# Performance work log

Measured on AMD Instinct MI355X. Metric: run time of the kernel, lower is better.

## Reference

```python
"""One inference step of a hybrid diffusion / flow-matching backbone (DEPTH interleaved layers).

Layer l uses token mixer (l mod 3):
  0 = global grouped-query attention, per-head q/k RMSNorm, 2-D axial rotary positions,
      swept in 128-query blocks;
  1 = windowed grouped-query attention (each latent token sees the latent tokens within
      +-128 positions) with a learned per-head sink logit, banded 128-query blocks;
  2 = 2-D neighbourhood attention over the latent grid (min(8, ROWS) x 16 clamped window,
      neighbours gathered per query block) with a learned per-head 2-D relative bias.
Every branch is widened with a SiLU gate path that multiplies the attention output before
the output projection (no separate channel mixer). Sandwich RMSNorm; adaLN shift / scale /
gate from SiLU(cond) through a per-layer linear map. Context tokens are an un-noised prefix
through the same weights: modulated by c_ctx, no position, they read only context tokens;
latent tokens read their latent keys plus ALL context keys in one softmax.

Inputs
  x_prompt (BATCH, SEQ, D_MODEL)            context tokens of new requests
  x_sample (DEC_BATCH, DEC_SEQ, D_MODEL)    noisy latent tokens (grid rows = DEC_SEQ // GRID_W)
  cache_k  (DEC_BATCH, DEPTH, PAST_LEN, N_KV_HEADS, HEAD_DIM)   cached context keys
  cache_v  (DEC_BATCH, DEPTH, PAST_LEN, N_KV_HEADS, HEAD_DIM)   cached context values
  c        (DEC_BATCH, D_MODEL)             conditioning vector of the latent requests
  weights  c_ctx, w_mod, b_mod, norm_pre, norm_post, w_in, q_norm, k_norm, w_out,
           sink_logit, na_rel_bias
Output tuple
  (y_prompt    (BATCH, SEQ, D_MODEL),
   y_sample    (DEC_BATCH, DEC_SEQ, D_MODEL),
   new_cache_k (BATCH, DEPTH, SEQ, N_KV_HEADS, HEAD_DIM),
   new_cache_v (BATCH, DEPTH, SEQ, N_KV_HEADS, HEAD_DIM))
"""
import jax, jax.numpy as jnp
from jax import lax

D_MODEL = 1024
BATCH = 16
SEQ = 256
DEPTH = 4
DEC_BATCH = 8
DEC_SEQ = 4096
PAST_LEN = 256

GRID_W = 64
N_MIXERS = 3
N_HEADS = 16
N_KV_HEADS = 4
HEAD_DIM = 64
GROUP = N_HEADS // N_KV_HEADS
ATTN_WIDTH = N_HEADS * HEAD_DIM
KV_WIDTH = N_KV_HEADS * HEAD_DIM
IN_WIDTH = 2 * ATTN_WIDTH + 2 * KV_WIDTH
Q_BLOCK = 128
WINDOW = 128
NA_MAX_ROWS = 8
NA_COLS = 16
ROPE_BASE = 10000.0
ROPE_PAIRS = HEAD_DIM // 4
EPS = 1e-6
NEG_INF = -1e30
N_B_LAYERS = (DEPTH + 1) // N_MIXERS
N_C_LAYERS = DEPTH // N_MIXERS


def rms_norm(x, g):
    xf = x.astype(jnp.float32)
    y = xf * lax.rsqrt(jnp.mean(xf * xf, axis=-1, keepdims=True) + EPS)
    return (y * g.astype(jnp.float32)).astype(x.dtype)


def rope_tables(n):
    t = jnp.arange(n, dtype=jnp.int32)
    row = (t // GRID_W).astype(jnp.float32)
    col = (t % GRID_W).astype(jnp.float32)
    inv = ROPE_BASE ** (-jnp.arange(ROPE_PAIRS, dtype=jnp.float32) / ROPE_PAIRS)
    ang = jnp.concatenate([row[:, None] * inv, col[:, None] * inv], axis=-1)
    return jnp.cos(ang), jnp.sin(ang)


def apply_rope(x, cos, sin):
    half = HEAD_DIM // 2
    xf = x.astype(jnp.float32)
    x1, x2 = xf[..., :half], xf[..., half:]
    c_, s_ = cos[None, :, None, :], sin[None, :, None, :]
    return jnp.concatenate([x1 * c_ - x2 * s_, x2 * c_ + x1 * s_], axis=-1).astype(x.dtype)


def modulation(cond, w_mod_l, b_mod_l):
    m = jax.nn.silu(cond) @ w_mod_l + b_mod_l
    return jnp.split(m, 3, axis=-1)


def project(u, w_in_l, q_g, k_g):
    b_, t_ = u.shape[:2]
    p = u @ w_in_l
    q, k, v, z = jnp.split(p, [ATTN_WIDTH, ATTN_WIDTH + KV_WIDTH, ATTN_WIDTH + 2 * KV_WIDTH], axis=-1)
    q = rms_norm(q.reshape(b_, t_, N_HEADS, HEAD_DIM), q_g)
    k = rms_norm(k.reshape(b_, t_, N_KV_HEADS, HEAD_DIM), k_g)
    v = v.reshape(b_, t_, N_KV_HEADS, HEAD_DIM)
    return q, k, v, z


def softmax_with_sink(s, sink):
    if sink is None:
        return jax.nn.softmax(s, axis=-1)
    sk = sink.astype(jnp.float32)[None, :, :, None, None]
    m = jnp.maximum(jnp.max(s, axis=-1, keepdims=True), sk)
    p = jnp.exp(s - m)
    return p / (jnp.sum(p, axis=-1, keepdims=True) + jnp.exp(sk - m))


def to_blocks(q):
    b_, t_ = q.shape[:2]
    return q.reshape(b_, t_ // Q_BLOCK, Q_BLOCK, N_KV_HEADS, GROUP, HEAD_DIM).transpose(1, 0, 2, 3, 4, 5)


def from_blocks(o):
    nb, b_ = o.shape[:2]
    return o.transpose(1, 0, 2, 3, 4, 5).reshape(b_, nb * Q_BLOCK, ATTN_WIDTH)


def dense_attention(q, k, v, sink):
    scale = HEAD_DIM ** -0.5

    def block(qb):
        s = jnp.einsum('bqhgd,bkhd->bhgqk', qb * scale, k, preferred_element_type=jnp.float32)
        p = softmax_with_sink(s, sink).astype(v.dtype)
        return jnp.einsum('bhgqk,bkhd->bqhgd', p, v)

    return from_blocks(lax.map(block, to_blocks(q)))


def window_attention(q, k, v, k_ctx, v_ctx, sink):
    scale = HEAD_DIM ** -0.5
    n = q.shape[1]
    pad = ((0, 0), (WINDOW, WINDOW), (0, 0), (0, 0))
    kp, vp = jnp.pad(k, pad), jnp.pad(v, pad)
    band = Q_BLOCK + 2 * WINDOW
    kofs = jnp.arange(band) - WINDOW
    rel = kofs[None, :] - jnp.arange(Q_BLOCK)[:, None]

    def block(args):
        b, qb = args
        start = b * Q_BLOCK
        kb = lax.dynamic_slice_in_dim(kp, start, band, axis=1)
        vb = lax.dynamic_slice_in_dim(vp, start, band, axis=1)
        kpos = start + kofs
        valid = (jnp.abs(rel) <= WINDOW) & ((kpos >= 0) & (kpos < n))[None, :]
        qs = qb * scale
        s_loc = jnp.einsum('bqhgd,bkhd->bhgqk', qs, kb, preferred_element_type=jnp.float32)
        s_loc = jnp.where(valid, s_loc, NEG_INF)
        s_ctx = jnp.einsum('bqhgd,bkhd->bhgqk', qs, k_ctx, preferred_element_type=jnp.float32)
        p = softmax_with_sink(jnp.concatenate([s_loc, s_ctx], axis=-1), sink).astype(v.dtype)
        return (jnp.einsum('bhgqk,bkhd->bqhgd', p[..., :band], vb)
                + jnp.einsum('bhgqk,bkhd->bqhgd', p[..., band:], v_ctx))

    nb = n // Q_BLOCK
    return from_blocks(lax.map(block, (jnp.arange(nb), to_blocks(q))))


def neighborhood_attention(q, k, v, k_ctx, v_ctx, bias_table):
    scale = HEAD_DIM ** -0.5
    n = q.shape[1]
    rows = n // GRID_W
    wr = min(NA_MAX_ROWS, rows)
    wc = NA_COLS
    n_nb = wr * wc
    kr = jnp.arange(wr)
    kc = jnp.arange(wc)
    bias_h = bias_table.reshape(N_KV_HEADS, GROUP, 2 * NA_MAX_ROWS - 1, 2 * NA_COLS - 1)

    def block(args):
        b, qb = args
        t = b * Q_BLOCK + jnp.arange(Q_BLOCK)
        r, c_ = t // GRID_W, t % GRID_W
        rs = jnp.clip(r - wr // 2, 0, rows - wr)
        cs = jnp.clip(c_ - wc // 2, 0, GRID_W - wc)
        key_r = jnp.broadcast_to(rs[:, None, None] + kr[None, :, None], (Q_BLOCK, wr, wc))
        key_c = jnp.broadcast_to(cs[:, None, None] + kc[None, None, :], (Q_BLOCK, wr, wc))
        idx = (key_r * GRID_W + key_c).reshape(Q_BLOCK, n_nb)
        dr = (key_r - r[:, None, None] + NA_MAX_ROWS - 1).reshape(Q_BLOCK, n_nb)
        dc = (key_c - c_[:, None, None] + NA_COLS - 1).reshape(Q_BLOCK, n_nb)
        bias = bias_h[:, :, dr, dc].astype(jnp.float32)
        kb = jnp.take(k, idx, axis=1)
        vb = jnp.take(v, idx, axis=1)
        qs = qb * scale
        s_loc = jnp.einsum('bqhgd,bqkhd->bhgqk', qs, kb, preferred_element_type=jnp.float32) + bias[None]
        s_ctx = jnp.einsum('bqhgd,bkhd->bhgqk', qs, k_ctx, preferred_element_type=jnp.float32)
        p = jax.nn.softmax(jnp.concatenate([s_loc, s_ctx], axis=-1), axis=-1).astype(v.dtype)
        return (jnp.einsum('bhgqk,bqkhd->bqhgd', p[..., :n_nb], vb)
                + jnp.einsum('bhgqk,bkhd->bqhgd', p[..., n_nb:], v_ctx))

    nb = n // Q_BLOCK
    return from_blocks(lax.map(block, (jnp.arange(nb), to_blocks(q))))


def branch_out(o, z, w_out_l):
    return (o * jax.nn.silu(z)) @ w_out_l


def setup_inputs(seed: int = 0) -> dict:
    key = jax.random.key(seed)
    ks = jax.random.split(key, 17)
    f32 = jnp.float32
    nrm = lambda k_, shape: jax.random.normal(k_, shape, dtype=f32)
    return {
        'x_prompt': nrm(ks[0], (BATCH, SEQ, D_MODEL)),
        'x_sample': nrm(ks[1], (DEC_BATCH, DEC_SEQ, D_MODEL)),
        'cache_k': nrm(ks[2], (DEC_BATCH, DEPTH, PAST_LEN, N_KV_HEADS, HEAD_DIM)),
        'cache_v': nrm(ks[3], (DEC_BATCH, DEPTH, PAST_LEN, N_KV_HEADS, HEAD_DIM)),
        'c': nrm(ks[4], (DEC_BATCH, D_MODEL)),
        'c_ctx': nrm(ks[5], (D_MODEL,)),
        'w_mod': nrm(ks[6], (DEPTH, D_MODEL, 3 * D_MODEL)) * (0.5 * D_MODEL ** -0.5),
        'b_mod': nrm(ks[7], (DEPTH, 3 * D_MODEL)) * 0.02,
        'norm_pre': 1.0 + 0.05 * nrm(ks[8], (DEPTH, D_MODEL)),
        'norm_post': 1.0 + 0.05 * nrm(ks[9], (DEPTH, D_MODEL)),
        'w_in': nrm(ks[10], (DEPTH, D_MODEL, IN_WIDTH)) * D_MODEL ** -0.5,
        'q_norm': 1.0 + 0.05 * nrm(ks[11], (DEPTH, HEAD_DIM)),
        'k_norm': 1.0 + 0.05 * nrm(ks[12], (DEPTH, HEAD_DIM)),
        'w_out': nrm(ks[13], (DEPTH, ATTN_WIDTH, D_MODEL)) * ATTN_WIDTH ** -0.5,
        'sink_logit': 0.5 * nrm(ks[14], (N_B_LAYERS, N_HEADS)),
        'na_rel_bias': 0.1 * nrm(ks[15], (N_C_LAYERS, N_HEADS, 2 * NA_MAX_ROWS - 1, 2 * NA_COLS - 1)),
    }


def reference(x_prompt, x_sample, cache_k, cache_v, c, c_ctx, w_mod, b_mod, norm_pre, norm_post,
              w_in, q_norm, k_norm, w_out, sink_logit, na_rel_bias):
    n_lat = x_sample.shape[1]
    cos, sin = rope_tables(n_lat)
    h_ctx, h_lat = x_prompt, x_sample
    new_k, new_v = [], []
    for l in range(DEPTH):
        kind = l % N_MIXERS
        sink = sink_logit[l // N_MIXERS].reshape(N_KV_HEADS, GROUP) if kind == 1 else None

        shift, scl, gate = modulation(c_ctx, w_mod[l], b_mod[l])
        u = rms_norm(h_ctx, norm_pre[l]) * (1 + scl) + shift
        q, k, v, z = project(u, w_in[l], q_norm[l], k_norm[l])
        new_k.append(k)
        new_v.append(v)
        o = dense_attention(q, k, v, sink)
        h_ctx = h_ctx + gate * rms_norm(branch_out(o, z, w_out[l]), norm_post[l])

        shift, scl, gate = modulation(c, w_mod[l], b_mod[l])
        u = rms_norm(h_lat, norm_pre[l]) * (1 + scl[:, None, :]) + shift[:, None, :]
        q, k, v, z = project(u, w_in[l], q_norm[l], k_norm[l])
        k_ctx, v_ctx = cache_k[:, l], cache_v[:, l]
        if kind == 0:
            q, k = apply_rope(q, cos, sin), apply_rope(k, cos, sin)
            o = dense_attention(q, jnp.concatenate([k, k_ctx], axis=1),
                                jnp.concatenate([v, v_ctx], axis=1), None)
        elif kind == 1:
            q, k = apply_rope(q, cos, sin), apply_rope(k, cos, sin)
            o = window_attention(q, k, v, k_ctx, v_ctx, sink)
        else:
            o = neighborhood_attention(q, k, v, k_ctx, v_ctx, na_rel_bias[l // N_MIXERS])
        h_lat = h_lat + gate[:, None, :] * rms_norm(branch_out(o, z, w_out[l]), norm_post[l])

    new_cache_k = jnp.stack(new_k, axis=1)
    new_cache_v = jnp.stack(new_v, axis=1)
    return (h_ctx, h_lat, new_cache_k, new_cache_v)
```

## Files before the change

kernel.hip:

```cpp
#include <hip/hip_runtime.h>
#include <cstdio>
#include <cstdint>
__device__ __forceinline__ int opq_tid() { int t = threadIdx.x; asm volatile("" : "+v"(t)); return t; }
__device__ __forceinline__ int opq_s(int v) { asm volatile("" : "+s"(v)); return v; }
namespace pg8 {
#define PG8_LAS __attribute__((address_space(3)))
typedef unsigned short bf16_t;
typedef short bf16x8 __attribute__((ext_vector_type(8)));
typedef float f32x4 __attribute__((ext_vector_type(4)));
typedef unsigned u32x4 __attribute__((ext_vector_type(4)));
constexpr int BM = 256, BK = 64, HALF = 128, HTB = HALF * BK * 2  , STAGE_BYTES = 8 * HTB, NXCD = 8, WGM = 8;

__host__ __device__ __forceinline__ int lds_byte(int r, int c) { const int st = (r >> 4) * 2 + (c >> 5), rr = r & 15, cc = c & 31, ob = rr * 64 + cc * 2; return st * 1024 + (ob ^ (((ob >> 9) & 1) << 5)); }
__host__ __device__ __forceinline__ void stage_rc(int b, int& R, int& C) { const int st = b / 1024, sb = b % 1024, swz = sb ^ (((sb >> 9) & 1) << 5); R = (st >> 1) * 16 + swz / 64; C = (st & 1) * 32 + (swz % 64) / 2; }
__host__ __device__ __forceinline__ int perm32(int rho) { const int n = rho >> 4, i = rho & 15; return 8 * (i >> 2) + 4 * n + (i & 3); }

struct Unit { int pm, pn; };
struct Gemm { const bf16_t* A; const bf16_t* Bt; int M, N, K; };

struct StaticOrder {
    int nM, nN, nwg, G, c;
    __host__ __device__ void init(int M, int N, int G_, int c_) { nM = M / BM; nN = N / BM; nwg = nM * nN; G = G_; c = c_; }
    __host__ __device__ bool next(int i, Unit& u) const {
        const long L = (long)i * G + c; if (L >= nwg) return false;
        int wgid = (int)L; { const int q = nwg / NXCD, r = nwg % NXCD, xcd = wgid % NXCD, off = wgid / NXCD; wgid = (xcd < r ? xcd * (q + 1) : r * (q + 1) + (xcd - r) * q) + off; }
        const int nig = WGM * nN, gid = wgid / nig, fm = gid * WGM, gsz = (nM - fm) < WGM ? (nM - fm) : WGM;
        u.pm = fm + ((wgid % nig) % gsz); u.pn = (wgid % nig) / gsz; return true;
    }
    __device__ __forceinline__ void a_ready(const Unit&) const {}
    __device__ __forceinline__ void done(const Unit&) const {}
};

__device__ __forceinline__ unsigned cvt_pk_bf16(float lo, float hi) { unsigned r; asm volatile("v_cvt_pk_bf16_f32 %0, %1, %2" : "=v"(r) : "v"(lo), "v"(hi)); return r; }
typedef float f32x2 __attribute__((ext_vector_type(2)));
__device__ __forceinline__ f32x2 gelu_pk(f32x2 v) {
    const f32x2 av = __builtin_elementwise_abs(v), d = av * 0.2316418882f + 1.0f;
    f32x2 t; t.x = __builtin_amdgcn_rcpf(d.x); t.y = __builtin_amdgcn_rcpf(d.y);
    f32x2 q = t * 0.5307027145f + (-0.7265760135f); q = q * t + 0.7107068705f; q = q * t + (-0.142248368f); q = q * t + 0.127414796f; q = q * t;
    const f32x2 s = (v * v) * (-0.72134752044f);
    f32x2 e; e.x = __builtin_amdgcn_exp2f(s.x); e.y = __builtin_amdgcn_exp2f(s.y);
    const f32x2 m = v * (q * e), r = v - m;
    f32x2 o; o.x = v.x < 0.f ? m.x : r.x; o.y = v.y < 0.f ? m.y : r.y; return o;
}

template <int ACT  > struct EpiBf16 {
    static constexpr bool PERM = true, AFTER_DRAIN = false; static_assert(ACT == 0 || ACT == 1, "EpiBf16: ACT is 0 (none) or 1 (gelu_pk)");
    bf16_t* O; int ldc; const float* bias; int split_cols; size_t split_stride; float scale0;
    __device__ __forceinline__ void operator()(const f32x4 (&acc)[2][2][4][2], const Unit& u, int wr, int wc, int fr, int fq) const {
        const int row0 = u.pm * BM + wr * 64 + fr; int colt = u.pn * BM; bf16_t* base = O;
        float sc = 1.f; if (split_cols) { const int t = colt / split_cols; base += (size_t)t * split_stride; colt -= t * split_cols; if (t == 0) sc = scale0; }
        const int col0 = colt + wc * 32 + 8 * fq, bcol0 = u.pn * BM + wc * 32 + 8 * fq;
        f32x4 bv[2][2];
#pragma unroll
        for (int bj = 0; bj < 2; ++bj)
#pragma unroll
            for (int n = 0; n < 2; ++n) bv[bj][n] = bias ? *(const f32x4*)(bias + bcol0 + bj * HALF + 4 * n) : (f32x4){0.f, 0.f, 0.f, 0.f};
#pragma unroll
        for (int ai = 0; ai < 2; ++ai)
#pragma unroll
            for (int m = 0; m < 4; ++m) { bf16_t* rowp = base + (size_t)(row0 + ai * HALF + m * 16) * ldc + col0;
#pragma unroll
                for (int bj = 0; bj < 2; ++bj) { f32x4 v0 = acc[ai][bj][m][0] + bv[bj][0], v1 = acc[ai][bj][m][1] + bv[bj][1];
                    if (ACT == 1) { f32x2 a = gelu_pk((f32x2){v0[0], v0[1]}), b = gelu_pk((f32x2){v0[2], v0[3]}), c = gelu_pk((f32x2){v1[0], v1[1]}), d = gelu_pk((f32x2){v1[2], v1[3]});
                        v0 = (f32x4){a.x, a.y, b.x, b.y}; v1 = (f32x4){c.x, c.y, d.x, d.y}; }
                    v0 = v0 * sc; v1 = v1 * sc; u32x4 w; w.x = cvt_pk_bf16(v0[0], v0[1]); w.y = cvt_pk_bf16(v0[2], v0[3]); w.z = cvt_pk_bf16(v1[0], v1[1]); w.w = cvt_pk_bf16(v1[2], v1[3]);
                    *(u32x4*)(rowp + bj * HALF) = w; } }
    }
};
__device__ __forceinline__ float silu_f(float x) { return x * __builtin_amdgcn_rcpf(1.0f + __builtin_amdgcn_exp2f(-1.4426950408889634f * x)); }
__device__ __forceinline__ u32x4 pack8(const f32x4 a, const f32x4 b) { u32x4 w; w.x = cvt_pk_bf16(a[0], a[1]); w.y = cvt_pk_bf16(a[2], a[3]); w.z = cvt_pk_bf16(b[0], b[1]); w.w = cvt_pk_bf16(b[2], b[3]); return w; }
constexpr int MCTX = 4096, LROWS = 4352  ;
struct EpiIn {
    static constexpr bool PERM = true, AFTER_DRAIN = false;
    bf16_t *Q, *Z, *KL, *VL, *KC, *VC; float *outK, *outV;
    const float *qg, *kg, *rc, *rs; int rope, layer; float qscale;
    __device__ __forceinline__ void operator()(const f32x4 (&acc)[2][2][4][2], const Unit& u, int wr, int wc, int fr, int fq) const {
        const int pn = u.pn; const bool ctx = u.pm < (MCTX / BM);
        if (pn >= 6) {
#pragma unroll
            for (int ai = 0; ai < 2; ++ai)
#pragma unroll
                for (int m = 0; m < 4; ++m) { const int row = u.pm * BM + ai * HALF + wr * 64 + m * 16 + fr;
                    bf16_t* dst = Z + (size_t)row * 1024 + (pn - 6) * 256 + 64 * wc + 8 * fq;
#pragma unroll
                    for (int bj = 0; bj < 2; ++bj) { f32x4 a = acc[ai][bj][m][0], b = acc[ai][bj][m][1];
#pragma unroll
                        for (int e = 0; e < 4; ++e) { a[e] = silu_f(a[e]); b[e] = silu_f(b[e]); }
                        *(u32x4*)(dst + 32 * bj) = pack8(a, b); } }
        } else if (pn == 5) {
#pragma unroll
            for (int ai = 0; ai < 2; ++ai)
#pragma unroll
                for (int m = 0; m < 4; ++m) { const int row = u.pm * BM + ai * HALF + wr * 64 + m * 16 + fr; const int col = 64 * wc + 8 * fq;
                    if (ctx) { bf16_t* dst = VC + (size_t)row * 256 + col; float* od = outV + ((size_t)((row >> 8) * 4 + layer) * 256 + (row & 255)) * 256 + col;
#pragma unroll
                        for (int bj = 0; bj < 2; ++bj) { *(u32x4*)(dst + 32 * bj) = pack8(acc[ai][bj][m][0], acc[ai][bj][m][1]); *(f32x4*)(od + 32 * bj) = acc[ai][bj][m][0]; *(f32x4*)(od + 32 * bj + 4) = acc[ai][bj][m][1]; }
                    } else { const int ml = row - MCTX; bf16_t* dst = VL + ((size_t)(ml >> 12) * LROWS + 256 + (ml & 4095)) * 256 + col;
#pragma unroll
                        for (int bj = 0; bj < 2; ++bj) *(u32x4*)(dst + 32 * bj) = pack8(acc[ai][bj][m][0], acc[ai][bj][m][1]); } }
        } else {
            const bool isq = pn < 4; const float* gp = (isq ? qg : kg) + 8 * fq;
            const f32x4 g00 = *(const f32x4*)(gp), g01 = *(const f32x4*)(gp + 4), g10 = *(const f32x4*)(gp + 32), g11 = *(const f32x4*)(gp + 36);
            const float sc = isq ? qscale : 1.0f;
#pragma unroll
            for (int ai = 0; ai < 2; ++ai)
#pragma unroll
                for (int m = 0; m < 4; ++m) { const int row = u.pm * BM + ai * HALF + wr * 64 + m * 16 + fr;
                    f32x4 x00 = acc[ai][0][m][0], x01 = acc[ai][0][m][1], x10 = acc[ai][1][m][0], x11 = acc[ai][1][m][1];
                    float ss = 0.f;
#pragma unroll
                    for (int e = 0; e < 4; ++e) ss += x00[e] * x00[e] + x01[e] * x01[e] + x10[e] * x10[e] + x11[e] * x11[e];
                    ss += __shfl_xor(ss, 16); ss += __shfl_xor(ss, 32);
                    const float r = __builtin_amdgcn_rsqf(ss * (1.0f / 64.0f) + 1e-6f);
                    x00 = x00 * r * g00; x01 = x01 * r * g01; x10 = x10 * r * g10; x11 = x11 * r * g11;
                    if (!ctx && rope) { const int t = (row - MCTX) & 4095; const int pos = (fq < 2) ? (t >> 6) : (t & 63); const float* cp = rc + pos * 16 + 8 * (fq & 1); const float* sp = rs + pos * 16 + 8 * (fq & 1);
                        const f32x4 c0 = *(const f32x4*)cp, c1 = *(const f32x4*)(cp + 4), s0 = *(const f32x4*)sp, s1 = *(const f32x4*)(sp + 4);
                        const f32x4 a0 = x00 * c0 - x10 * s0, b0 = x10 * c0 + x00 * s0, a1 = x01 * c1 - x11 * s1, b1 = x11 * c1 + x01 * s1;
                        x00 = a0; x10 = b0; x01 = a1; x11 = b1; }
                    if (isq) { bf16_t* dst = Q + (size_t)row * 1024 + (4 * pn + wc) * 64 + 8 * fq;
                        *(u32x4*)(dst) = pack8(x00 * sc, x01 * sc); *(u32x4*)(dst + 32) = pack8(x10 * sc, x11 * sc);
                    } else if (ctx) { const int col = 64 * wc + 8 * fq; bf16_t* dst = KC + (size_t)row * 256 + col; float* od = outK + ((size_t)((row >> 8) * 4 + layer) * 256 + (row & 255)) * 256 + col;
                        *(u32x4*)(dst) = pack8(x00, x01); *(u32x4*)(dst + 32) = pack8(x10, x11);
                        *(f32x4*)(od) = x00; *(f32x4*)(od + 4) = x01; *(f32x4*)(od + 32) = x10; *(f32x4*)(od + 36) = x11;
                    } else { const int ml = row - MCTX; bf16_t* dst = KL + ((size_t)(ml >> 12) * LROWS + 256 + (ml & 4095)) * 256 + 64 * wc + 8 * fq;
                        *(u32x4*)(dst) = pack8(x00, x01); *(u32x4*)(dst + 32) = pack8(x10, x11); } }
        }
    }
};
struct EpiOut {
    static constexpr bool PERM = true, AFTER_DRAIN = false;
    bf16_t* Y; float* SSQ;
    __device__ __forceinline__ void operator()(const f32x4 (&acc)[2][2][4][2], const Unit& u, int wr, int wc, int fr, int fq) const {
#pragma unroll
        for (int ai = 0; ai < 2; ++ai)
#pragma unroll
            for (int m = 0; m < 4; ++m) { const int row = u.pm * BM + ai * HALF + wr * 64 + m * 16 + fr; bf16_t* dst = Y + (size_t)row * 1024 + u.pn * BM + 32 * wc + 8 * fq; float ss = 0.f;
#pragma unroll
                for (int bj = 0; bj < 2; ++bj) { const f32x4 a = acc[ai][bj][m][0], b = acc[ai][bj][m][1];
#pragma unroll
                    for (int e = 0; e < 4; ++e) ss += a[e] * a[e] + b[e] * b[e];
                    *(u32x4*)(dst + bj * HALF) = pack8(a, b); }
                ss += __shfl_xor(ss, 16); ss += __shfl_xor(ss, 32);
                if (fq == 0) SSQ[(size_t)row * 16 + u.pn * 4 + wc] = ss; }
    }
};

template <class Epi, class Sched, bool ALIGN_EPI = false, bool SP2 = false>
__device__ __forceinline__ void gemm_phase(PG8_LAS unsigned char* lds, const Gemm g, const Sched& S, const Epi& E) {
    const int tid = opq_tid(), wid = __builtin_amdgcn_readfirstlane(tid >> 6), lane = tid & 63, wr = wid >> 2, wc = wid & 3, fr = lane & 15, fq = lane >> 4;
    const int K = g.K, nt = K / BK;
    unsigned voffA[2], voffB[2];
#pragma unroll
    for (int i = 0; i < 2; ++i) { int R, C; stage_rc(tid * 16 + i * 8192, R, C); const int Rb = Epi::PERM ? ((R & ~31) + perm32(R & 31)) : R;
        voffA[i] = (unsigned)(R * K + C) * 2u; voffB[i] = (unsigned)(Rb * K + C) * 2u; }
    const size_t kstep = (size_t)(BK * 2);
    const size_t hstep = (size_t)HALF * K * 2;
    const size_t tstep = 2 * hstep;
    const unsigned ldsw = (unsigned)wid * 1024u;
    const int aoff = lds_byte(wr * 64 + fr, fq * 8), boff = lds_byte(wc * 32 + fr, fq * 8);
#define PG8_SA(b, h) (((b) * 2 + (h)) * HTB)
#define PG8_SB(b, h) ((4 + (b) * 2 + (h)) * HTB)
#define PG8_STAGE(bufoff, gbase, voff) do { _Pragma("unroll") for (int _i = 0; _i < 2; ++_i) \
        __builtin_amdgcn_global_load_lds((const unsigned*)((const char*)(gbase) + (voff)[_i]), (PG8_LAS unsigned*)(lds + (bufoff) + ldsw + _i * 8192), 16, 0, 0); } while (0)
#define PG8_LDA(dst, b, h) do { _Pragma("unroll") for (int m = 0; m < 4; ++m) _Pragma("unroll") for (int k = 0; k < 2; ++k) dst[m][k] = *(const PG8_LAS bf16x8*)(lds + PG8_SA(b, h) + aoff + m * 2048 + k * 1024); } while (0)
#define PG8_LDB(dst, b, h) do { _Pragma("unroll") for (int n = 0; n < 2; ++n) _Pragma("unroll") for (int k = 0; k < 2; ++k) dst[n][k] = *(const PG8_LAS bf16x8*)(lds + PG8_SB(b, h) + boff + n * 2048 + k * 1024); } while (0)
#define PG8_MMA(ai, bj, At, Bt) do { __builtin_amdgcn_s_setprio(1); _Pragma("unroll") for (int m = 0; m < 4; ++m) _Pragma("unroll") for (int n = 0; n < 2; ++n) _Pragma("unroll") for (int k = 0; k < 2; ++k) \
        acc[ai][bj][m][n] = __builtin_amdgcn_mfma_f32_16x16x32_bf16(Bt[n][k], At[m][k], acc[ai][bj][m][n], 0, 0, 0); __builtin_amdgcn_s_setprio(0); } while (0)
#define PG8_WAIT_V(n) asm volatile("s_waitcnt vmcnt(" #n ")" ::: "memory")
#define PG8_WAIT_L(n) asm volatile("s_waitcnt lgkmcnt(" #n ")" ::: "memory")
#define PG8_BAR __builtin_amdgcn_s_barrier()
#define PG8_SCHED __builtin_amdgcn_sched_barrier(0)
    Unit cur, nxt; int ui = 0;
    if (!S.next(0, cur)) return;
    f32x4 acc[2][2][4][2];
#pragma unroll
    for (int a = 0; a < 2; ++a)
#pragma unroll
        for (int b = 0; b < 2; ++b)
#pragma unroll
            for (int m = 0; m < 4; ++m)
#pragma unroll
                for (int n = 0; n < 2; ++n) acc[a][b][m][n] = (f32x4){0.f, 0.f, 0.f, 0.f};
    bf16x8 At[4][2], B0[2][2], B1[2][2];
    const char* cA = (const char*)g.A + (size_t)cur.pm * tstep; const char* cB = (const char*)g.Bt + (size_t)cur.pn * tstep;
    S.a_ready(cur);
    if constexpr (SP2) {
        PG8_STAGE(PG8_SB(0, 0), cB, voffB); PG8_STAGE(PG8_SB(0, 1), cB + hstep, voffB); PG8_STAGE(PG8_SA(0, 0), cA, voffA); PG8_STAGE(PG8_SA(0, 1), cA + hstep, voffA);
        if (wr == 1) PG8_BAR;
        PG8_WAIT_V(2); PG8_BAR;
        PG8_STAGE(PG8_SB(1, 0), cB + kstep, voffB); PG8_STAGE(PG8_SA(1, 0), cA + kstep, voffA); PG8_STAGE(PG8_SB(1, 1), cB + hstep + kstep, voffB);
        PG8_WAIT_V(6); PG8_BAR;
    } else {
        PG8_STAGE(PG8_SB(0, 0), cB, voffB); PG8_STAGE(PG8_SA(0, 0), cA, voffA); PG8_STAGE(PG8_SB(0, 1), cB + hstep, voffB); PG8_STAGE(PG8_SA(0, 1), cA + hstep, voffA);
        if (wr == 1) PG8_BAR;
        PG8_WAIT_V(4); PG8_BAR;
        PG8_STAGE(PG8_SB(1, 0), cB + kstep, voffB); PG8_STAGE(PG8_SA(1, 0), cA + kstep, voffA); PG8_STAGE(PG8_SB(1, 1), cB + hstep + kstep, voffB);
        PG8_WAIT_V(6); PG8_BAR;
    }
    for (;;) {
        const bool has_next = S.next(ui + 1, nxt);
        const char* nA = has_next ? (const char*)g.A + (size_t)nxt.pm * tstep : cA; const char* nB = has_next ? (const char*)g.Bt + (size_t)nxt.pn * tstep : cB;
        for (int t = 0; t < nt; t += 2) {
            const bool last = (t == nt - 2);
            const char* a1 = cA + (size_t)(t + 1) * kstep;
            const char* a2 = last ? nA : cA + (size_t)(t + 2) * kstep; const char* b2 = last ? nB : cB + (size_t)(t + 2) * kstep;
            const char* a3 = a2 + kstep; const char* b3 = b2 + kstep;
            if (last && has_next) S.a_ready(nxt);
            if constexpr (SP2) {
            PG8_LDB(B0, 0, 0); PG8_LDB(B1, 0, 1); PG8_SCHED; PG8_LDA(At, 0, 0); PG8_STAGE(PG8_SA(1, 1), a1 + hstep, voffA);
            PG8_WAIT_V(8); PG8_WAIT_L(0); PG8_BAR; PG8_MMA(0, 0, At, B0); PG8_MMA(0, 1, At, B1); PG8_BAR; PG8_SCHED;
            PG8_LDA(At, 0, 1); PG8_STAGE(PG8_SB(0, 0), b2, voffB); PG8_STAGE(PG8_SB(0, 1), b2 + hstep, voffB); PG8_STAGE(PG8_SA(0, 0), a2, voffA);
            PG8_WAIT_V(8); PG8_WAIT_L(0); PG8_BAR; PG8_MMA(1, 0, At, B0); PG8_MMA(1, 1, At, B1); PG8_BAR; PG8_SCHED;
            PG8_LDB(B0, 1, 0); PG8_LDB(B1, 1, 1); PG8_SCHED; PG8_LDA(At, 1, 0); PG8_STAGE(PG8_SA(0, 1), a2 + hstep, voffA);
            PG8_WAIT_V(8); PG8_WAIT_L(0); PG8_BAR; PG8_MMA(0, 0, At, B0); PG8_MMA(0, 1, At, B1); PG8_BAR; PG8_SCHED;
            PG8_LDA(At, 1, 1); PG8_STAGE(PG8_SB(1, 0), b3, voffB); PG8_STAGE(PG8_SB(1, 1), b3 + hstep, voffB); PG8_STAGE(PG8_SA(1, 0), a3, voffA);
            PG8_WAIT_V(8); PG8_WAIT_L(0); PG8_BAR; PG8_MMA(1, 0, At, B0); PG8_MMA(1, 1, At, B1); PG8_BAR; PG8_SCHED;
            } else {
            PG8_LDB(B0, 0, 0); PG8_SCHED; PG8_LDA(At, 0, 0); PG8_STAGE(PG8_SA(1, 1), a1 + hstep, voffA);
            PG8_WAIT_L(8); PG8_BAR; PG8_WAIT_L(0); PG8_MMA(0, 0, At, B0); PG8_BAR; PG8_SCHED;
            PG8_LDB(B1, 0, 1); PG8_STAGE(PG8_SB(0, 0), b2, voffB);
            PG8_BAR; PG8_WAIT_L(0); PG8_MMA(0, 1, At, B1); PG8_BAR;
            PG8_LDA(At, 0, 1); PG8_STAGE(PG8_SA(0, 0), a2, voffA);
            PG8_BAR; PG8_WAIT_L(0); PG8_MMA(1, 0, At, B0); PG8_BAR; PG8_SCHED;
            PG8_STAGE(PG8_SB(0, 1), b2 + hstep, voffB);
            PG8_WAIT_V(6); PG8_BAR; PG8_MMA(1, 1, At, B1); PG8_BAR;
            PG8_LDB(B0, 1, 0); PG8_SCHED; PG8_LDA(At, 1, 0); PG8_STAGE(PG8_SA(0, 1), a2 + hstep, voffA);
            PG8_WAIT_L(8); PG8_BAR; PG8_WAIT_L(0); PG8_MMA(0, 0, At, B0); PG8_BAR; PG8_SCHED;
            PG8_LDB(B1, 1, 1); PG8_STAGE(PG8_SB(1, 0), b3, voffB);
            PG8_BAR; PG8_WAIT_L(0); PG8_MMA(0, 1, At, B1); PG8_BAR;
            PG8_LDA(At, 1, 1); PG8_STAGE(PG8_SA(1, 0), a3, voffA);
            PG8_BAR; PG8_WAIT_L(0); PG8_MMA(1, 0, At, B0); PG8_BAR; PG8_SCHED;
            PG8_STAGE(PG8_SB(1, 1), b3 + hstep, voffB);
            PG8_WAIT_V(6); PG8_BAR; PG8_MMA(1, 1, At, B1); PG8_BAR;
            }
        }
        if constexpr (ALIGN_EPI) { if (wr == 0) PG8_BAR; }
        if constexpr (!Epi::AFTER_DRAIN) { E(acc, cur, wr, wc, fr, fq); S.done(cur); }
        if (!has_next) break;
#pragma unroll
        for (int a = 0; a < 2; ++a)
#pragma unroll
            for (int b = 0; b < 2; ++b)
#pragma unroll
                for (int m = 0; m < 4; ++m)
#pragma unroll
                    for (int n = 0; n < 2; ++n) acc[a][b][m][n] = (f32x4){0.f, 0.f, 0.f, 0.f};
        cur = nxt; cA = nA; cB = nB; ++ui;
        if constexpr (ALIGN_EPI) { if (wr == 1) PG8_BAR; }
    }
    PG8_WAIT_V(0);
    if constexpr (!ALIGN_EPI) { if (wr == 0) PG8_BAR; }
    PG8_BAR;
    if constexpr (Epi::AFTER_DRAIN) { E.fused(acc, cur, wr, wc, fr, fq, lds, wid, lane); S.done(cur); }
#undef PG8_SA
#undef PG8_SB
#undef PG8_STAGE
#undef PG8_LDA
#undef PG8_LDB
#undef PG8_MMA
#undef PG8_WAIT_V
#undef PG8_WAIT_L
#undef PG8_BAR
#undef PG8_SCHED
}
}

#ifndef PG8_SP2
#define PG8_SP2 true
#endif
#ifndef PG8_ALIGN
#define PG8_ALIGN true
#endif
#include <hip/hip_bf16.h>
#include <cmath>
namespace attn_body {
using bf16=__hip_bfloat16;
using bf16x8=__attribute__((ext_vector_type(8)))short;
using s16x4=__attribute__((ext_vector_type(4)))short;
using f32x16=__attribute__((ext_vector_type(16)))float;
using u32x4=__attribute__((ext_vector_type(4)))unsigned;
constexpr int NHEAD=16,D=64,DM=NHEAD*D,KP=256;
constexpr int NW=8,QBLK=32,QB=QBLK*NW,KVBLK=64;
constexpr int ATTN_PITCH=DM, ATTN_UNIT_ROWS=QB;
__device__ __forceinline__ int crow(int r,int hi){return (r&3)+8*(r>>2)+4*hi;}
#define SBAR() __builtin_amdgcn_sched_barrier(0)
constexpr int NSLOT=3, SLOTB=8192;
constexpr int LDS_K=0, LDS_V=NSLOT*SLOTB, LDS_WS=2*NSLOT*SLOTB, LDS_OST=LDS_WS+NW*64*4, LDS_BIAS=LDS_OST+NW*4096, LDS_BYTES=LDS_BIAS+2048;
constexpr float C2=0.125f*1.4426950408889634f;
__device__ __forceinline__ void glds16(const void*gsrc,unsigned lds_dst){unsigned keep;
  asm volatile("s_mov_b32 %0, m0\n\ts_mov_b32 m0, %2\n\ts_nop 0\n\tglobal_load_lds_dwordx4 %1, off\n\ts_mov_b32 m0, %0":"=&s"(keep):"v"(gsrc),"s"(lds_dst):"memory");}
__device__ __forceinline__ float max3f(float a,float b,float c){float r;asm("v_max3_f32 %0, %1, %2, %3":"=v"(r):"v"(a),"v"(b),"v"(c));return r;}
__device__ __forceinline__ float max2f(float a,float b){float r;asm("v_max_f32_e32 %0, %1, %2":"=v"(r):"v"(a),"v"(b));return r;}
__device__ __forceinline__ float fadd_s(float a,float b){float r;asm("v_add_f32_e32 %0, %1, %2":"=v"(r):"v"(a),"v"(b));return r;}
__device__ __forceinline__ float fsub_s(float a,float b){float r;asm("v_sub_f32_e32 %0, %1, %2":"=v"(r):"v"(a),"v"(b));return r;}
typedef float f32x2_t __attribute__((ext_vector_type(2))); typedef __bf16 bf16x2_t __attribute__((ext_vector_type(2)));
__device__ __forceinline__ unsigned cvtpk_s(float lo,float hi){f32x2_t v={lo,hi};bf16x2_t b=__builtin_convertvector(v,bf16x2_t);return __builtin_bit_cast(unsigned,b);}
#define WAIT_BAR(N) asm volatile("s_waitcnt vmcnt(" #N ") lgkmcnt(0)\n\ts_barrier":::"memory")

__device__ __forceinline__ void qkt(f32x16&p0,f32x16&p1,const char*Kslot,const bf16x8*qr,const f32x16&negm,int r32,int hi){
  const char*kb=Kslot+hi*1024+r32*16;
  #pragma unroll
  for(int d0=0;d0<4;++d0){
    const bf16x8 b0=*reinterpret_cast<const bf16x8*>(kb+d0*2048);
    const bf16x8 b1=*reinterpret_cast<const bf16x8*>(kb+d0*2048+512);
    if(d0==0){p0=__builtin_amdgcn_mfma_f32_32x32x16_bf16(b0,qr[0],negm,0,0,0);p1=__builtin_amdgcn_mfma_f32_32x32x16_bf16(b1,qr[0],negm,0,0,0);}
    else{p0=__builtin_amdgcn_mfma_f32_32x32x16_bf16(b0,qr[d0],p0,0,0,0);p1=__builtin_amdgcn_mfma_f32_32x32x16_bf16(b1,qr[d0],p1,0,0,0);}}
}
typedef __attribute__((address_space(3))) const char* lds_cptr;
typedef short v4i16_t __attribute__((ext_vector_type(4)));
__device__ __forceinline__ void kload8(bf16x8*kf,lds_cptr kp){
  kf[0]=*(const __attribute__((address_space(3))) bf16x8*)(kp);      kf[1]=*(const __attribute__((address_space(3))) bf16x8*)(kp+512);
  kf[2]=*(const __attribute__((address_space(3))) bf16x8*)(kp+2048); kf[3]=*(const __attribute__((address_space(3))) bf16x8*)(kp+2560);
  kf[4]=*(const __attribute__((address_space(3))) bf16x8*)(kp+4096); kf[5]=*(const __attribute__((address_space(3))) bf16x8*)(kp+4608);
  kf[6]=*(const __attribute__((address_space(3))) bf16x8*)(kp+6144); kf[7]=*(const __attribute__((address_space(3))) bf16x8*)(kp+6656);
}
__device__ __forceinline__ void kload2(bf16x8*kf,lds_cptr kp,int j){ kf[2*j]=*(const __attribute__((address_space(3))) bf16x8*)(kp+j*2048); kf[2*j+1]=*(const __attribute__((address_space(3))) bf16x8*)(kp+j*2048+512); }
__device__ __forceinline__ s16x4 vtr(lds_cptr p){ return __builtin_bit_cast(s16x4,__builtin_amdgcn_ds_read_tr16_b64_v4i16((__attribute__((address_space(3))) v4i16_t*)p)); }
__device__ __forceinline__ float rowmax(const f32x16&p0,const f32x16&p1){
  float a=max3f(p0[0],p0[1],p1[0]),b=max3f(p0[2],p0[3],p1[1]);a=max3f(a,p1[2],p1[3]);
  #pragma unroll
  for(int r=4;r<16;r+=4){a=max3f(a,p0[r],p0[r+1]);b=max3f(b,p0[r+2],p0[r+3]);a=max3f(a,p1[r],p1[r+1]);b=max3f(b,p1[r+2],p1[r+3]);}
  const float m=max2f(a,b);
  auto rr=__builtin_amdgcn_permlane32_swap(__float_as_uint(m),__float_as_uint(m),false,false);
  return max2f(__uint_as_float(rr[0]),__uint_as_float(rr[1]));
}
__device__ __forceinline__ void pv(f32x16*o,int vb,bf16x8 pa0,bf16x8 pa1,bf16x8 pa2,bf16x8 pa3){
  #pragma unroll
  for(int d0=0;d0<2;++d0){s16x4 lo[4],hi[4];
    #pragma unroll
    for(int ks=0;ks<4;++ks){
      asm volatile("ds_read_b64_tr_b16 %0,%1 offset:%c2":"=&v"(lo[ks]):"v"(vb),"i"(d0*4096+ks*1024):"memory");
      asm volatile("ds_read_b64_tr_b16 %0,%1 offset:%c2":"=&v"(hi[ks]):"v"(vb),"i"(d0*4096+ks*1024+512):"memory");}
    asm volatile("s_waitcnt lgkmcnt(0)":::"memory");SBAR();
    #define PK(k) (bf16x8){lo[k][0],lo[k][1],lo[k][2],lo[k][3],hi[k][0],hi[k][1],hi[k][2],hi[k][3]}
    o[d0]=__builtin_amdgcn_mfma_f32_32x32x16_bf16(pa0,PK(0),o[d0],0,0,0);
    o[d0]=__builtin_amdgcn_mfma_f32_32x32x16_bf16(pa1,PK(1),o[d0],0,0,0);
    o[d0]=__builtin_amdgcn_mfma_f32_32x32x16_bf16(pa2,PK(2),o[d0],0,0,0);
    o[d0]=__builtin_amdgcn_mfma_f32_32x32x16_bf16(pa3,PK(3),o[d0],0,0,0);
    #undef PK
  }
}


template<int MODE> __device__ __forceinline__ const f32x16& pick(const f32x16&c,const f32x16&negm){ if constexpr(MODE!=0) return c; else return negm; }
template<int MODE> __device__ __forceinline__ void cinit(f32x16&c0,f32x16&c1,const f32x16&negm,int t,int hi,int qpos,int ltok0,const __attribute__((address_space(3))) float*btab){
  c0=negm; c1=negm;
  if(t>=4){ const float NEG=-INFINITY;
    if constexpr(MODE==1){ const int d0=ltok0+64*(t-4)+4*hi-qpos+128;
      #pragma unroll
      for(int r=0;r<16;++r){ const int d=d0+(r&3)+8*(r>>2); if((unsigned)d>256u)c0[r]=NEG; if((unsigned)(d+32)>256u)c1[r]=NEG; } }
    else { const int rq=qpos>>6,cq=qpos&63; const int rs=min(max(rq-4,0),56),cs=min(max(cq-8,0),48); const int kr=(ltok0>>6)+(t-4);
      const bool rowok=(unsigned)(kr-rs)<8u; const int ib=(kr-rq+7)*31+15-cq;
      #pragma unroll
      for(int r=0;r<16;++r){ const int kc=4*hi+(r&3)+8*(r>>2);
        const bool ok0=rowok&&((unsigned)(kc-cs)<16u), ok1=rowok&&((unsigned)(kc+32-cs)<16u);
        const float b0=btab[ok0?ib+kc:0], b1=btab[ok1?ib+kc+32:0];
        c0[r]=ok0?(negm[r]+b0):NEG; c1[r]=ok1?(negm[r]+b1):NEG; } } }
}
#ifndef ATTN_STORE16
#define ATTN_STORE16(p,v) (*(u32x4*)(p)=(v))
#endif
template<int THRL,int MODE> __device__ __forceinline__ void attn_unit(const bf16*Qu,const bf16*__restrict__ Kh,const bf16*__restrict__ Vh,bf16*Ou,const bf16*Zu,const int NT,const int lrow,const int qtok0,const int ltok0,const float sink2,char*shm){
  const int tid=opq_tid(),lane=tid&63,r32=lane&31,hi=lane>>5; const int wid=__builtin_amdgcn_readfirstlane(tid>>6);
  const bf16*Qw=Qu+(long)(wid*QBLK)*DM;
  const unsigned lds0=(unsigned)(uintptr_t)shm;
  float*wsf=(float*)(shm+LDS_WS)+wid*64;
  const bf16*ksrc=Kh+(long)lane*KP+wid*8;
  const bf16*vsrc=Vh+(long)(16*(wid&3)+(lane>>2))*KP+(wid>>2)*32+(lane&3)*8;
  const unsigned kdst=lds0+LDS_K+wid*1024, vdst=lds0+LDS_V+wid*1024;
  #define TROW(t) (((t)<4)?64*(t):lrow+64*((t)-4))
  #define DMA_K(t,slot) glds16(ksrc+(long)TROW(t)*KP,(unsigned)__builtin_amdgcn_readfirstlane(kdst+(slot)))
  #define DMA_V(t,slot) glds16(vsrc+(long)TROW(t)*KP,(unsigned)__builtin_amdgcn_readfirstlane(vdst+(slot)))
  const int vb0=(int)(lds0+LDS_V)+((lane>>4)&1)*32+(lane&3)*8+(4*hi+((lane&15)>>2))*64;
  const char*Kbase=shm+LDS_K; bf16x8 kf[8];
  const lds_cptr shm3=(lds_cptr)shm; const lds_cptr kp0=shm3+LDS_K+hi*1024+r32*16; const lds_cptr vp0=shm3+LDS_V+((lane>>4)&1)*32+(lane&3)*8+(4*hi+((lane&15)>>2))*64;
  DMA_K(0,0);DMA_V(0,0);DMA_K(1,SLOTB);
  bf16x8 qr[4];
  #pragma unroll
  for(int d0=0;d0<4;++d0)qr[d0]=*reinterpret_cast<const bf16x8*>(&Qw[(long)r32*DM+d0*16+hi*8]);
  float mhat=0.f,l_reg=0.f;f32x16 o[2];o[0]=f32x16{};o[1]=f32x16{};f32x16 negm=f32x16{};asm volatile("":"+v"(negm));
  const int qpos=qtok0+wid*QBLK+r32; const __attribute__((address_space(3))) float* btab=(const __attribute__((address_space(3))) float*)((lds_cptr)shm+LDS_BIAS);
  bool resc=false;
  #define START(P0,P1) do{ const float rm=rowmax(P0,P1); resc=false; \
    { const float dl=rm; mhat=fadd_s(mhat,dl); \
      _Pragma("unroll") for(int r=0;r<16;++r){P0[r]=fsub_s(P0[r],dl);P1[r]=fsub_s(P1[r],dl);} \
      _Pragma("unroll") for(int r=0;r<16;++r)negm[r]=-mhat; asm volatile("":"+v"(negm)); } \
    _Pragma("unroll") for(int r=0;r<16;++r)P0[r]=__builtin_amdgcn_exp2f(P0[r]); }while(0)
  #define RESC() do{ if(resc){ asm volatile("s_waitcnt lgkmcnt(0)":::"memory"); \
      _Pragma("unroll") for(int d_=0;d_<2;++d_) _Pragma("unroll") for(int r=0;r<16;++r)o[d_][r]*=wsf[crow(r,hi)]; } }while(0)
  f32x16 pA0,pA1,pB0,pB1;
  int sl_prev=0,sl_cur=0,sl_next=SLOTB;
  #define ROT() do{sl_prev=sl_cur;sl_cur=sl_next;sl_next=(sl_next==(NSLOT-1)*SLOTB)?0:sl_next+SLOTB;}while(0)
  DMA_K(2,2*SLOTB);
  WAIT_BAR(3);
  qkt(pA0,pA1,Kbase,qr,negm,r32,hi);asm volatile("s_nop 15\n\ts_nop 7":"+v"(pA0),"+v"(pA1));
  START(pA0,pA1);
  _Pragma("unroll") for(int r=0;r<16;++r)pA1[r]=__builtin_amdgcn_exp2f(pA1[r]);
  WAIT_BAR(0);
  DMA_K(3,0);DMA_V(1,SLOTB);
  ROT();
  kload8(kf,kp0+sl_cur);
  WAIT_BAR(2);
  s16x4 vlo[8],vhi[8]; u32x4 pw0,pw1,pw2,pw3;
  #define PKW(P,B) cvtpk_s(P[B],P[B+1])
  #define PAF(k) __builtin_bit_cast(bf16x8,pw##k)
  #define VFR(i) (bf16x8){vlo[i][0],vlo[i][1],vlo[i][2],vlo[i][3],vhi[i][0],vhi[i][1],vhi[i][2],vhi[i][3]}
  #define PIN(x) asm volatile("":"+v"(x))
  #define MX3(a,b,c) __builtin_fmaxf(__builtin_fmaxf((a),(b)),(c))
  #define GAPA(MF,A0,A1,A2,A3,W0,W1,PW) do{ MF; sacc+=A0; sacc+=A1; sacc+=A2; sacc+=A3; PIN(sacc); W0; W1; PIN(PW); SBAR(); }while(0)
  #define EX(v) __builtin_amdgcn_exp2f(v)
  #define GAPB(MF,X,B) do{ MF; X[B]=EX(X[B]); X[B+1]=EX(X[B+1]); X[B+2]=EX(X[B+2]); X[B+3]=EX(X[B+3]); PIN(X); SBAR(); }while(0)
  #define VRD(i) do{ vlo[i]=vtr(vp_+(((i)>>2)*4096+((i)&3)*1024)); vhi[i]=vtr(vp_+(((i)>>2)*4096+((i)&3)*1024+512)); }while(0)
  #define KRD(G,j) do{ if(G){ kload2(kf,kp0+sl_next,j); SBAR(); } }while(0)
  #define STEP(C0,C1,P0,P1,t,GK,GV,GL) do{ if constexpr(MODE!=0){ cinit<MODE>(C0,C1,negm,(t),hi,qpos,ltok0,btab); } SBAR(); \
    const lds_cptr vp_=vp0+sl_prev; \
    VRD(0); SBAR(); float sacc=(P0[0]+P0[1]); \
    GAPA(C0=__builtin_amdgcn_mfma_f32_32x32x16_bf16(kf[0],qr[0],pick<MODE>(C0,negm),0,0,0), P0[2],P0[3],P0[4],P0[5],     pw0[0]=PKW(P0,0), pw0[1]=PKW(P0,2), pw0); \
    VRD(4); SBAR(); GAPA(C1=__builtin_amdgcn_mfma_f32_32x32x16_bf16(kf[1],qr[0],pick<MODE>(C1,negm),0,0,0), P0[6],P0[7],P0[8],P0[9],     pw0[2]=PKW(P0,4), pw0[3]=PKW(P0,6), pw0); \
    VRD(1); SBAR(); GAPA(C0=__builtin_amdgcn_mfma_f32_32x32x16_bf16(kf[2],qr[1],C0,0,0,0),   P0[10],P0[11],P0[12],P0[13], pw1[0]=PKW(P0,8), pw1[1]=PKW(P0,10), pw1); \
    VRD(5); SBAR(); GAPA(C1=__builtin_amdgcn_mfma_f32_32x32x16_bf16(kf[3],qr[1],C1,0,0,0),   P0[14],P0[15],P1[0],P1[1],   pw1[2]=PKW(P0,12),pw1[3]=PKW(P0,14), pw1); \
    VRD(2); SBAR(); GAPA(C0=__builtin_amdgcn_mfma_f32_32x32x16_bf16(kf[4],qr[2],C0,0,0,0),   P1[2],P1[3],P1[4],P1[5],     pw2[0]=PKW(P1,0), pw2[1]=PKW(P1,2), pw2); \
    VRD(6); SBAR(); GAPA(C1=__builtin_amdgcn_mfma_f32_32x32x16_bf16(kf[5],qr[2],C1,0,0,0),   P1[6],P1[7],P1[8],P1[9],     pw2[2]=PKW(P1,4), pw2[3]=PKW(P1,6), pw2); \
    VRD(3); SBAR(); GAPA(C0=__builtin_amdgcn_mfma_f32_32x32x16_bf16(kf[6],qr[3],C0,0,0,0),   P1[10],P1[11],P1[12],P1[13], pw3[0]=PKW(P1,8), pw3[1]=PKW(P1,10), pw3); \
    VRD(7); SBAR(); GAPA(C1=__builtin_amdgcn_mfma_f32_32x32x16_bf16(kf[7],qr[3],C1,0,0,0),   P1[14],P1[15],0.f,0.f,       pw3[2]=PKW(P1,12),pw3[3]=PKW(P1,14), pw3); \
    l_reg+=sacc; \
    if(GK){DMA_K((t)+3,sl_cur);} if(GV){DMA_V((t)+1,sl_next);} \
    { float a=MX3(C0[0],C0[1],C1[0]),b=MX3(C0[2],C0[3],C1[1]); a=MX3(a,C1[2],C1[3]); \
      _Pragma("unroll") for(int r=4;r<16;r+=4){a=MX3(a,C0[r],C0[r+1]);b=MX3(b,C0[r+2],C0[r+3]);a=MX3(a,C1[r],C1[r+1]);b=MX3(b,C1[r+2],C1[r+3]);} \
      float rm=__builtin_fmaxf(a,b); { auto rr=__builtin_amdgcn_permlane32_swap(__float_as_uint(rm),__float_as_uint(rm),false,false); rm=__builtin_fmaxf(__uint_as_float(rr[0]),__uint_as_float(rr[1])); } \
      resc=false; \
      if(__builtin_expect(__any(rm>(float)THRL),0)){ const float dl=__builtin_fmaxf(rm,0.f); mhat+=dl; \
        _Pragma("unroll") for(int r=0;r<16;++r){C0[r]-=dl;C1[r]-=dl;} \
        _Pragma("unroll") for(int r=0;r<16;++r)negm[r]=-mhat; asm volatile("":"+v"(negm)); \
        const float f=__builtin_amdgcn_exp2f(-dl); l_reg*=f; if(hi==0)wsf[r32]=f; resc=true; } } \
    SBAR(); \
    GAPB(o[0]=__builtin_amdgcn_mfma_f32_32x32x16_bf16(PAF(0),VFR(0),o[0],0,0,0), C0,0); \
    GAPB(o[1]=__builtin_amdgcn_mfma_f32_32x32x16_bf16(PAF(0),VFR(4),o[1],0,0,0), C0,4); \
    KRD(GL,0); GAPB(o[0]=__builtin_amdgcn_mfma_f32_32x32x16_bf16(PAF(1),VFR(1),o[0],0,0,0), C0,8); \
    KRD(GL,1); GAPB(o[1]=__builtin_amdgcn_mfma_f32_32x32x16_bf16(PAF(1),VFR(5),o[1],0,0,0), C0,12); \
    KRD(GL,2); GAPB(o[0]=__builtin_amdgcn_mfma_f32_32x32x16_bf16(PAF(2),VFR(2),o[0],0,0,0), C1,0); \
    KRD(GL,3); GAPB(o[1]=__builtin_amdgcn_mfma_f32_32x32x16_bf16(PAF(2),VFR(6),o[1],0,0,0), C1,4); \
    GAPB(o[0]=__builtin_amdgcn_mfma_f32_32x32x16_bf16(PAF(3),VFR(3),o[0],0,0,0), C1,8); \
    GAPB(o[1]=__builtin_amdgcn_mfma_f32_32x32x16_bf16(PAF(3),VFR(7),o[1],0,0,0), C1,12); \
    }while(0)
  int t=1;
  for(;t+5<NT;t+=2){
    STEP(pB0,pB1,pA0,pA1,t,true,true,true);     WAIT_BAR(2); RESC(); ROT();
    STEP(pA0,pA1,pB0,pB1,t+1,true,true,true);   WAIT_BAR(2); RESC(); ROT();
  }
  #define ENDW(tt) do{ if((tt)+3<NT){WAIT_BAR(2);} else if((tt)+2<NT){WAIT_BAR(1);} else {WAIT_BAR(0);} }while(0)
  for(;t+1<NT;t+=2){
    STEP(pB0,pB1,pA0,pA1,t,(t+3<NT),(t+1<NT),(t+1<NT));       ENDW(t);   RESC(); ROT();
    STEP(pA0,pA1,pB0,pB1,t+1,(t+4<NT),(t+2<NT),(t+2<NT));     ENDW(t+1); RESC(); ROT();
  }
  STEP(pB0,pB1,pA0,pA1,NT-1,false,false,false); RESC();
  { float sacc=pB0[0]+pB0[1]; _Pragma("unroll") for(int r=2;r<16;++r)sacc+=pB0[r]; _Pragma("unroll") for(int r=0;r<16;++r)sacc+=pB1[r]; l_reg+=sacc;
    pw0=(u32x4){PKW(pB0,0),PKW(pB0,2),PKW(pB0,4),PKW(pB0,6)};pw1=(u32x4){PKW(pB0,8),PKW(pB0,10),PKW(pB0,12),PKW(pB0,14)};pw2=(u32x4){PKW(pB1,0),PKW(pB1,2),PKW(pB1,4),PKW(pB1,6)};pw3=(u32x4){PKW(pB1,8),PKW(pB1,10),PKW(pB1,12),PKW(pB1,14)};
    SBAR(); pv(o,vb0+sl_cur,PAF(0),PAF(1),PAF(2),PAF(3)); }
  #undef PKW
  #undef PAF
  #undef VFR
  #undef PIN
  #undef MX3
  #undef GAPA
  #undef GAPB
  #undef EX
  #undef VRD
  #undef KRD
  #undef STEP
  #undef ENDW
  {auto rr=__builtin_amdgcn_permlane32_swap(__float_as_uint(l_reg),__float_as_uint(l_reg),false,false);l_reg=__uint_as_float(rr[0])+__uint_as_float(rr[1]);}
  l_reg+=__builtin_amdgcn_exp2f(sink2-mhat);
  if(hi==0)wsf[32+r32]=l_reg;asm volatile("s_waitcnt lgkmcnt(0)":::"memory");
  float rli[16];
  #pragma unroll
  for(int r=0;r<16;++r)rli[r]=__builtin_amdgcn_rcpf(wsf[32+crow(r,hi)]);
  bf16*Ow=Ou+(long)(wid*QBLK)*DM; const bf16*Zw=Zu+(long)(wid*QBLK)*DM;
  { bf16*stg=(bf16*)(shm+LDS_OST)+wid*2048;
    #pragma unroll
    for(int r=0;r<16;++r){const int orow=crow(r,hi);
      #pragma unroll
      for(int d0=0;d0<2;++d0)stg[orow*64+d0*32+r32]=__float2bfloat16(o[d0][r]*rli[r]);}
    asm volatile("s_waitcnt lgkmcnt(0)":::"memory");
    #pragma unroll
    for(int i=0;i<4;++i){const int row=i*8+(lane>>3),ch=lane&7; u32x4 v=*(const u32x4*)(stg+row*64+ch*8); const u32x4 z=*(const u32x4*)(Zw+(long)row*DM+ch*8);
      _Pragma("unroll") for(int e=0;e<4;++e){ const float lo=__uint_as_float(v[e]<<16)*__uint_as_float(z[e]<<16), hi2=__uint_as_float(v[e]&0xffff0000u)*__uint_as_float(z[e]&0xffff0000u); v[e]=cvtpk_s(lo,hi2); }
      ATTN_STORE16(Ow+(long)row*DM+ch*8,v);} }
  asm volatile("s_waitcnt lgkmcnt(0)\n\ts_barrier":::"memory");
  #undef DMA_K
  #undef DMA_V
  #undef TROW
  #undef START
  #undef RESC
  #undef ROT
}
constexpr int ATTN_LDS_BYTES=LDS_BYTES;
#undef SBAR
#undef WAIT_BAR
}
#include <hip/hip_cooperative_groups.h>
namespace cg = cooperative_groups;
#define GAS __attribute__((address_space(1)))
#define LAS __attribute__((address_space(3)))
typedef unsigned short bf16;
typedef unsigned v4u __attribute__((ext_vector_type(4)));
typedef unsigned v2u __attribute__((ext_vector_type(2)));
typedef float f32x4 __attribute__((ext_vector_type(4)));
#define LDS_WAIT() asm volatile("s_waitcnt lgkmcnt(0)" ::: "memory")
__device__ __forceinline__ unsigned f2bf(float f) { unsigned u = __builtin_bit_cast(unsigned, f); return (u + 0x7fffu + ((u >> 16) & 1u)) >> 16; }
__device__ __forceinline__ unsigned pk2(float lo, float hi) { return f2bf(lo) | (f2bf(hi) << 16); }

constexpr int NWAVES = 8;
constexpr int DM = 1024, NCTX = 4096, NLAT = 32768, MROWS = NCTX + NLAT, INW = 2560, DEPTH = 4, LROWS = 4352;
constexpr float EPS = 1e-6f, LOG2E = 1.4426950408889634f;
constexpr size_t MiB = 1u << 20;
constexpr size_t WS_ROPEC = 0, WS_ROPES = 4096, WS_BIAS2 = 8192, WS_SINK2 = 40960, WS_MOD = 65536;
constexpr size_t WS_WIN = 2 * MiB, WS_WOUT = 22 * MiB, WS_SSQ = 30 * MiB, WS_KC = 33 * MiB, WS_VC = 35 * MiB, WS_KL = 38 * MiB, WS_VL = 56 * MiB;
constexpr size_t WS_UY = 74 * MiB, WS_QO = 146 * MiB, WS_Z = 218 * MiB, WS_END = 290 * MiB;
constexpr int LDS_BYTES = 147456;
static_assert(attn_body::ATTN_LDS_BYTES <= 131072 && pg8::STAGE_BYTES <= 131072, "phase scratch");

__device__ __forceinline__ float wave_sum(float v) {
#pragma unroll
    for (int o = 1; o < 64; o <<= 1) v += __shfl_xor(v, o);
    return v;
}
template <bool PERMW>
__device__ __forceinline__ void p0_transpose_item(const float* W, int K, int N, bf16* WT, LAS float* scr, int item, int lane) {
    const int nblk = N / 32, kb = item / nblk, nb = item % nblk, k0 = 64 * kb, n0 = 32 * nb;
#pragma unroll 8
    for (int i = 0; i < 32; ++i) { const int kk = 2 * i + (lane >> 5); scr[kk * 33 + (lane & 31)] = W[(size_t)(k0 + kk) * N + n0 + (lane & 31)]; }
    LDS_WAIT(); asm volatile("" ::: "memory");
    int r0 = n0;
    if (PERMW) { const int a = n0 & 255; r0 = (n0 & ~255) + 128 * ((a >> 5) & 1) + 32 * (a >> 6); }
    const int c = lane & 7;
#pragma unroll
    for (int j = 0; j < 4; ++j) { const int n = (lane >> 3) + 8 * j; const LAS float* s = scr + (8 * c) * 33 + n;
        v4u o; o.x = pk2(s[0 * 33], s[1 * 33]); o.y = pk2(s[2 * 33], s[3 * 33]); o.z = pk2(s[4 * 33], s[5 * 33]); o.w = pk2(s[6 * 33], s[7 * 33]);
        *(v4u*)(WT + (size_t)(r0 + n) * K + k0 + 8 * c) = o; }
    LDS_WAIT(); asm volatile("" ::: "memory");
}

struct Args { const float* in[16]; float* out; unsigned char* ws; int ph_lo, ph_hi; };

__device__ __forceinline__ void phase_prologue(const Args& A, LAS unsigned char* lds) {
    const int tid = opq_tid(), lane = tid & 63, wave = __builtin_amdgcn_readfirstlane(tid >> 6), G = gridDim.x;
    unsigned char* ws = A.ws;
    const float *c = A.in[4], *c_ctx = A.in[5], *w_mod = A.in[6], *b_mod = A.in[7], *w_in = A.in[10], *w_out = A.in[13], *sink = A.in[14], *nab = A.in[15];
    {
        LAS float* scr = (LAS float*)(lds + wave * 16384);
        const int gw = blockIdx.x * NWAVES + wave, NGW = G * NWAVES;
        constexpr int I_IN = (DM / 64) * (INW / 32), I_OUT = (DM / 64) * (DM / 32), NITEMS = DEPTH * (I_IN + I_OUT);
        for (int it = gw; it < NITEMS; it += NGW) {
            if (it < DEPTH * I_IN) { const int l = it / I_IN, r = it % I_IN; p0_transpose_item<true>(w_in + (size_t)l * DM * INW, DM, INW, (bf16*)(ws + WS_WIN) + (size_t)l * INW * DM, scr, r, lane); }
            else { const int q = it - DEPTH * I_IN, l = q / I_OUT, r = q % I_OUT; p0_transpose_item<false>(w_out + (size_t)l * DM * DM, DM, DM, (bf16*)(ws + WS_WOUT) + (size_t)l * DM * DM, scr, r, lane); }
        }
    }
    __syncthreads();
    {
        LAS float* sc = (LAS float*)lds;
        LAS float* red = (LAS float*)(lds + 40960);
        for (int i = tid; i < 9 * 1024; i += NWAVES * 64) { const int j = i >> 10, k = i & 1023; const float v = (j == 0) ? c_ctx[k] : c[(j - 1) * 1024 + k]; sc[i] = v / (1.0f + __expf(-v)); }
        __syncthreads();
        float* MOD = (float*)(ws + WS_MOD);
        const int col = tid & 31, ks = tid >> 5;
        for (int un = blockIdx.x; un < DEPTH * 96; un += G) { const int l = un / 96, n0 = (un % 96) * 32;
            const float* wp = w_mod + ((size_t)l * DM + ks * 64) * 3072 + n0 + col;
            float acc[9];
#pragma unroll
            for (int j = 0; j < 9; ++j) acc[j] = 0.f;
            for (int k4 = 0; k4 < 64; k4 += 4) { const float w0 = wp[(size_t)(k4 + 0) * 3072], w1 = wp[(size_t)(k4 + 1) * 3072], w2 = wp[(size_t)(k4 + 2) * 3072], w3 = wp[(size_t)(k4 + 3) * 3072];
#pragma unroll
                for (int j = 0; j < 9; ++j) { const f32x4 s = *(const LAS f32x4*)(sc + j * 1024 + ks * 64 + k4); acc[j] += s[0] * w0 + s[1] * w1 + s[2] * w2 + s[3] * w3; } }
#pragma unroll
            for (int j = 0; j < 9; ++j) red[(ks * 9 + j) * 32 + col] = acc[j];
            __syncthreads();
            if (tid < 288) { const int j = tid >> 5; float s = b_mod[l * 3072 + n0 + col];
#pragma unroll
                for (int q = 0; q < 16; ++q) s += red[(q * 9 + j) * 32 + col];
                MOD[((size_t)l * 9 + j) * 3072 + n0 + col] = s; }
            __syncthreads();
        }
    }
    if (blockIdx.x == G - 1) {
        float* rc = (float*)(ws + WS_ROPEC); float* rs = (float*)(ws + WS_ROPES); float* b2 = (float*)(ws + WS_BIAS2); float* s2 = (float*)(ws + WS_SINK2);
        for (int i = tid; i < 1024; i += NWAVES * 64) { const int pos = i >> 4, p = i & 15; const float inv = powf(10000.0f, -(float)p / 16.0f); const float ang = (float)pos * inv; rc[i] = cosf(ang); rs[i] = sinf(ang); }
        for (int i = tid; i < 16 * 465; i += NWAVES * 64) b2[i] = nab[i] * LOG2E;
        if (tid < 16) s2[tid] = sink[tid] * LOG2E;
    }
}

__device__ __forceinline__ void phase_rows(const Args& A, int l) {
    const int tid = opq_tid(), lane = tid & 63, wave = __builtin_amdgcn_readfirstlane(tid >> 6), G = gridDim.x;
    unsigned char* ws = A.ws;
    const float* MOD = (const float*)(ws + WS_MOD);
    const float* norm_pre = A.in[8]; const float* norm_post = A.in[9];
    bf16* UY = (bf16*)(ws + WS_UY); const float* SSQ = (const float*)(ws + WS_SSQ);
    if (l < DEPTH) {
        const float* ck = A.in[2]; const float* cv = A.in[3]; bf16* KL = (bf16*)(ws + WS_KL); bf16* VL = (bf16*)(ws + WS_VL);
        for (int i = blockIdx.x * (NWAVES * 64) + tid; i < 8 * 256 * 64; i += G * NWAVES * 64) { const int b = i >> 14, r = i & 16383;
            const size_t src = ((size_t)(b * DEPTH + l) * 256 * 256) + (size_t)r * 4, dst = ((size_t)b * LROWS * 256) + (size_t)r * 4;
            const f32x4 k4 = *(const f32x4*)(ck + src), v4 = *(const f32x4*)(cv + src);
            v2u ko, vo; ko.x = pk2(k4[0], k4[1]); ko.y = pk2(k4[2], k4[3]); vo.x = pk2(v4[0], v4[1]); vo.y = pk2(v4[2], v4[3]);
            *(v2u*)(KL + dst) = ko; *(v2u*)(VL + dst) = vo; }
    }
    const int NGW = G * NWAVES, gw = blockIdx.x * NWAVES + wave, RPW = (MROWS + NGW - 1) / NGW;
    int cur = -1; f32x4 gg[4], gp[4], sh[4];
#pragma unroll
    for (int j = 0; j < 4; ++j) { gg[j] = (f32x4){0.f, 0.f, 0.f, 0.f}; gp[j] = gg[j]; sh[j] = gg[j]; }
    for (int i = 0; i < RPW; ++i) { const int row = gw * RPW + i; if (row >= MROWS) break;
        const int bidx = row < NCTX ? 0 : 1 + ((row - NCTX) >> 12);
        if (bidx != cur) { cur = bidx;
#pragma unroll
            for (int j = 0; j < 4; ++j) { const int cidx = lane * 4 + 256 * j;
                if (l > 0) { const f32x4 g = *(const f32x4*)(MOD + ((size_t)(l - 1) * 9 + bidx) * 3072 + 2048 + cidx), p = *(const f32x4*)(norm_post + (l - 1) * DM + cidx); gg[j] = g * p; }
                if (l < DEPTH) { const f32x4 s = *(const f32x4*)(MOD + ((size_t)l * 9 + bidx) * 3072 + 1024 + cidx), p = *(const f32x4*)(norm_pre + l * DM + cidx); gp[j] = p * (s + 1.0f); sh[j] = *(const f32x4*)(MOD + ((size_t)l * 9 + bidx) * 3072 + cidx); } } }
        const float* hsrc = (l <= 1) ? (row < NCTX ? A.in[0] + (size_t)row * DM : A.in[1] + (size_t)(row - NCTX) * DM) : A.out + (size_t)row * DM;
        f32x4 h[4];
#pragma unroll
        for (int j = 0; j < 4; ++j) h[j] = *(const f32x4*)(hsrc + lane * 4 + 256 * j);
        if (l > 0) { v2u y[4];
#pragma unroll
            for (int j = 0; j < 4; ++j) y[j] = *(const v2u*)(UY + (size_t)row * DM + lane * 4 + 256 * j);
            float s = lane < 16 ? SSQ[(size_t)row * 16 + lane] : 0.f; s = wave_sum(s);
            const float r = __builtin_amdgcn_rsqf(s * (1.0f / DM) + EPS);
#pragma unroll
            for (int j = 0; j < 4; ++j) { f32x4 yv; yv[0] = __uint_as_float(y[j].x << 16); yv[1] = __uint_as_float(y[j].x & 0xffff0000u); yv[2] = __uint_as_float(y[j].y << 16); yv[3] = __uint_as_float(y[j].y & 0xffff0000u);
                h[j] = h[j] + gg[j] * (yv * r); *(f32x4*)(A.out + (size_t)row * DM + lane * 4 + 256 * j) = h[j]; } }
        if (l < DEPTH) { float s2 = 0.f;
#pragma unroll
            for (int j = 0; j < 4; ++j) s2 += (h[j][0] * h[j][0] + h[j][1] * h[j][1]) + (h[j][2] * h[j][2] + h[j][3] * h[j][3]);
            s2 = wave_sum(s2); const float r2 = __builtin_amdgcn_rsqf(s2 * (1.0f / DM) + EPS);
#pragma unroll
            for (int j = 0; j < 4; ++j) { const f32x4 uv = h[j] * r2 * gp[j] + sh[j]; v2u o; o.x = pk2(uv[0], uv[1]); o.y = pk2(uv[2], uv[3]); *(v2u*)(UY + (size_t)row * DM + lane * 4 + 256 * j) = o; } }
    }
}

template <int MODE>
__device__ __forceinline__ void phase_attn(const Args& A, int l, char* lds) {
    using abf = attn_body::bf16;
    unsigned char* ws = A.ws; const int G = gridDim.x, bx = opq_s(blockIdx.x), tid = opq_tid();
    const abf* QO = (const abf*)(ws + WS_QO); const abf* Z = (const abf*)(ws + WS_Z);
    const abf* KL = (const abf*)(ws + WS_KL); const abf* VL = (const abf*)(ws + WS_VL); const abf* KC = (const abf*)(ws + WS_KC); const abf* VC = (const abf*)(ws + WS_VC);
    const float* sink2 = (const float*)(ws + WS_SINK2); const float* bias2 = (const float*)(ws + WS_BIAS2);
    for (int i = 0;; ++i) {
        int U;
        if (G == 256) { if (i >= 9) break; U = (i < 8) ? ((bx & 7) * 256 + i * 32 + (bx >> 3)) : 2048 + bx; }
        else { U = i * G + bx; if (U >= 2048 + 256) break; }
        if (U < 2048) { const int pair = U >> 6, b = pair >> 2, kvh = pair & 3, h = kvh * 4 + ((U >> 4) & 3), qb = U & 15, q0 = qb * 256;
            const size_t qoff = ((size_t)(NCTX + b * 4096 + q0)) * DM + h * 64; const size_t koff = (size_t)b * LROWS * 256 + kvh * 64;
            int NT, ltok0;
            if (MODE == 0) { NT = 68; ltok0 = 0; }
            else if (MODE == 1) { NT = 12; ltok0 = min(max(q0 - 128, 0), 4096 - 512); }
            else { NT = 16; ltok0 = 64 * min(max(4 * qb - 4, 0), 52);
                if (tid < 465) ((LAS float*)((LAS char*)lds + attn_body::LDS_BIAS))[tid] = bias2[h * 465 + tid]; }
            const float sk = (MODE == 1) ? sink2[h] : -INFINITY;
            attn_body::attn_unit<8, MODE>(QO + qoff, KL + koff, VL + koff, (abf*)(ws + WS_QO) + qoff, Z + qoff, NT, 256 + ltok0, q0, ltok0, sk, lds);
        } else { const int uc = U - 2048, bc = uc >> 4, h = uc & 15, kvh = h >> 2;
            const size_t qoff = ((size_t)bc * 256) * DM + h * 64; const size_t koff = (size_t)bc * 256 * 256 + kvh * 64;
            const float sk = (MODE == 1) ? sink2[h] : -INFINITY;
            attn_body::attn_unit<8, MODE>(QO + qoff, KC + koff, VC + koff, (abf*)(ws + WS_QO) + qoff, Z + qoff, 4, 0, 0, 0, sk, lds);
        }
    }
}

constexpr int N_PHASES = 18;
__global__ void __launch_bounds__(NWAVES * 64, 2) fwd_kernel(Args args) {
    extern __shared__ __attribute__((aligned(16))) unsigned char lds[];
    cg::grid_group grid = cg::this_grid();
    unsigned char* ws = args.ws;
    for (int ph = args.ph_lo; ph < args.ph_hi; ++ph) {
        if (ph == 0) phase_prologue(args, (LAS unsigned char*)lds);
        else if (ph == N_PHASES - 1) phase_rows(args, DEPTH);
        else { const int l = (ph - 1) >> 2, sub = (ph - 1) & 3;
            if (sub == 0) phase_rows(args, l);
            else if (sub == 1) {
                pg8::Gemm g{(const pg8::bf16_t*)(ws + WS_UY), (const pg8::bf16_t*)(ws + WS_WIN) + (size_t)l * INW * DM, MROWS, INW, DM};
                pg8::StaticOrder S; S.init(MROWS, INW, (int)gridDim.x, opq_s((int)blockIdx.x));
                pg8::EpiIn E{(pg8::bf16_t*)(ws + WS_QO), (pg8::bf16_t*)(ws + WS_Z), (pg8::bf16_t*)(ws + WS_KL), (pg8::bf16_t*)(ws + WS_VL), (pg8::bf16_t*)(ws + WS_KC), (pg8::bf16_t*)(ws + WS_VC),
                             args.out + (size_t)MROWS * DM, args.out + (size_t)MROWS * DM + (size_t)16 * DEPTH * 256 * 256,
                             args.in[11] + l * 64, args.in[12] + l * 64, (const float*)(ws + WS_ROPEC), (const float*)(ws + WS_ROPES), (l % 3) != 2, l, attn_body::C2};
                pg8::gemm_phase<pg8::EpiIn, pg8::StaticOrder, PG8_ALIGN, PG8_SP2>((PG8_LAS unsigned char*)lds, g, S, E);
            } else if (sub == 2) {
                const int kind = l % 3;
                if (kind == 0) phase_attn<0>(args, l, (char*)lds); else if (kind == 1) phase_attn<1>(args, l, (char*)lds); else phase_attn<2>(args, l, (char*)lds);
            } else {
                pg8::Gemm g{(const pg8::bf16_t*)(ws + WS_QO), (const pg8::bf16_t*)(ws + WS_WOUT) + (size_t)l * DM * DM, MROWS, DM, DM};
                pg8::StaticOrder S; S.init(MROWS, DM, (int)gridDim.x, opq_s((int)blockIdx.x));
                pg8::EpiOut E{(pg8::bf16_t*)(ws + WS_UY), (float*)(ws + WS_SSQ)};
                pg8::gemm_phase<pg8::EpiOut, pg8::StaticOrder, PG8_ALIGN, PG8_SP2>((PG8_LAS unsigned char*)lds, g, S, E);
            }
        }
        if (ph + 1 < args.ph_hi) grid.sync();
    }
}

#ifndef ONE_LAUNCH
#define ONE_LAUNCH 1
#endif
extern "C" void kernel_launch(void* const* d_in, const int* in_sizes, int n_in, void* d_out, int out_size, void* d_ws, size_t ws_size, hipStream_t stream) {
    static int grid = 0;
    if (grid == 0) {
        if (n_in != 16 || ws_size < WS_END) { fprintf(stderr, "kernel_launch: need 16 inputs and %zu bytes of workspace (got %d, %zu)\n", (size_t)WS_END, n_in, ws_size); grid = -1; return; }
        int dev = 0, cus = 0, per_cu = 0;
        (void)hipGetDevice(&dev); (void)hipDeviceGetAttribute(&cus, hipDeviceAttributeMultiprocessorCount, dev);
        if (hipFuncSetAttribute((const void*)fwd_kernel, hipFuncAttributeMaxDynamicSharedMemorySize, LDS_BYTES) != hipSuccess) { fprintf(stderr, "kernel_launch: hipFuncSetAttribute failed\n"); grid = -1; return; }
        if (hipOccupancyMaxActiveBlocksPerMultiprocessor(&per_cu, (const void*)fwd_kernel, NWAVES * 64, LDS_BYTES) != hipSuccess || per_cu < 1) { fprintf(stderr, "kernel_launch: occupancy query says %d\n", per_cu); per_cu = 1; }
        (void)hipGetLastError();
        grid = cus * per_cu;
    }
    if (grid < 0) return;
    Args a{};
    for (int i = 0; i < 16; ++i) a.in[i] = (const float*)d_in[i];
    a.out = (float*)d_out; a.ws = (unsigned char*)d_ws;
#if ONE_LAUNCH
    a.ph_lo = 0; a.ph_hi = N_PHASES;
    void* kargs[] = {&a};
    hipError_t e = hipLaunchCooperativeKernel((const void*)fwd_kernel, dim3(grid), dim3(NWAVES * 64), kargs, LDS_BYTES, stream);
    if (e != hipSuccess) fprintf(stderr, "cooperative launch failed: %s (grid %d)\n", hipGetErrorString(e), grid);
#else
    for (int ph = 0; ph < N_PHASES; ++ph) { a.ph_lo = ph; a.ph_hi = ph + 1; hipLaunchKernelGGL(fwd_kernel, dim3(grid), dim3(NWAVES * 64), LDS_BYTES, stream, a); }
#endif
}
```

Baseline: 3.668 ms.

## Fix softmax reference max, custom grid barrier, and swap attention/out-proj buffers

Attention now uses a fixed, precomputed per-layer upper bound on the logits as the softmax reference max, computed in the prologue from the q/k RMSNorm weights and the bias maximum. This removes the online row-max and rescale work from the attention inner loop, at the risk of exp underflow or precision loss if the bound is loose. The sink term is added to the denominator only in the windowed mode. Cooperative grid.sync is replaced by a hand-written atomic-counter barrier that needs a memset before launch. Attention output and out-projection buffers are swapped between UY and QO, thread ids come from mbcnt, and a PROBE_REP phase-repeat timing hook is added.

After: 3.393 ms. -7.5%, faster.

```diff
diff --git a/kernel.hip b/kernel.hip
--- a/kernel.hip
+++ b/kernel.hip
@@ -1,7 +1,7 @@
 #include <hip/hip_runtime.h>
 #include <cstdio>
 #include <cstdint>
-__device__ __forceinline__ int opq_tid() { int t = threadIdx.x; asm volatile("" : "+v"(t)); return t; }
+__device__ __forceinline__ int opq_tid(int wave_s) { int l; asm volatile("v_mbcnt_lo_u32_b32 %0, -1, 0\n\tv_mbcnt_hi_u32_b32 %0, -1, %0" : "=v"(l)); return wave_s * 64 + l; }
 __device__ __forceinline__ int opq_s(int v) { asm volatile("" : "+s"(v)); return v; }
 namespace pg8 {
 #define PG8_LAS __attribute__((address_space(3)))
@@ -146,8 +146,8 @@
 };
 
 template <class Epi, class Sched, bool ALIGN_EPI = false, bool SP2 = false>
-__device__ __forceinline__ void gemm_phase(PG8_LAS unsigned char* lds, const Gemm g, const Sched& S, const Epi& E) {
-    const int tid = opq_tid(), wid = __builtin_amdgcn_readfirstlane(tid >> 6), lane = tid & 63, wr = wid >> 2, wc = wid & 3, fr = lane & 15, fq = lane >> 4;
+__device__ __forceinline__ void gemm_phase(PG8_LAS unsigned char* lds, const Gemm g, const Sched& S, const Epi& E, const int wave_s) {
+    const int tid = opq_tid(wave_s), wid = __builtin_amdgcn_readfirstlane(tid >> 6), lane = tid & 63, wr = wid >> 2, wc = wid & 3, fr = lane & 15, fq = lane >> 4;
     const int K = g.K, nt = K / BK;
     unsigned voffA[2], voffB[2];
 #pragma unroll
@@ -273,6 +273,9 @@
 #endif
 #include <hip/hip_bf16.h>
 #include <cmath>
+#ifndef ATTN_FIXREF
+#define ATTN_FIXREF 1
+#endif
 namespace attn_body {
 using bf16=__hip_bfloat16;
 using bf16x8=__attribute__((ext_vector_type(8)))short;
@@ -360,8 +363,8 @@
 #ifndef ATTN_STORE16
 #define ATTN_STORE16(p,v) (*(u32x4*)(p)=(v))
 #endif
-template<int THRL,int MODE> __device__ __forceinline__ void attn_unit(const bf16*Qu,const bf16*__restrict__ Kh,const bf16*__restrict__ Vh,bf16*Ou,const bf16*Zu,const int NT,const int lrow,const int qtok0,const int ltok0,const float sink2,char*shm){
-  const int tid=opq_tid(),lane=tid&63,r32=lane&31,hi=lane>>5; const int wid=__builtin_amdgcn_readfirstlane(tid>>6);
+template<int THRL,int MODE> __device__ __forceinline__ void attn_unit(const bf16*Qu,const bf16*__restrict__ Kh,const bf16*__restrict__ Vh,bf16*Ou,const bf16*Zu,const int NT,const int lrow,const int qtok0,const int ltok0,const float sink2,const float mref,char*shm,const int wave_s){
+  const int tid=opq_tid(wave_s),lane=tid&63,r32=lane&31,hi=lane>>5; const int wid=__builtin_amdgcn_readfirstlane(tid>>6);
   const bf16*Qw=Qu+(long)(wid*QBLK)*DM;
   const unsigned lds0=(unsigned)(uintptr_t)shm;
   float*wsf=(float*)(shm+LDS_WS)+wid*64;
@@ -378,15 +381,16 @@
   bf16x8 qr[4];
   #pragma unroll
   for(int d0=0;d0<4;++d0)qr[d0]=*reinterpret_cast<const bf16x8*>(&Qw[(long)r32*DM+d0*16+hi*8]);
-  float mhat=0.f,l_reg=0.f;f32x16 o[2];o[0]=f32x16{};o[1]=f32x16{};f32x16 negm=f32x16{};asm volatile("":"+v"(negm));
+  constexpr bool FIXR=(ATTN_FIXREF!=0);
+  float mhat=FIXR?mref:0.f,l_reg=0.f;f32x16 o[2];o[0]=f32x16{};o[1]=f32x16{};f32x16 negm; _Pragma("unroll") for(int r=0;r<16;++r)negm[r]=-mhat; asm volatile("":"+v"(negm));
   const int qpos=qtok0+wid*QBLK+r32; const __attribute__((address_space(3))) float* btab=(const __attribute__((address_space(3))) float*)((lds_cptr)shm+LDS_BIAS);
   bool resc=false;
-  #define START(P0,P1) do{ const float rm=rowmax(P0,P1); resc=false; \
-    { const float dl=rm; mhat=fadd_s(mhat,dl); \
+  #define START(P0,P1) do{ if constexpr(!FIXR) { const float rm=rowmax(P0,P1); resc=false; \
+      const float dl=rm; mhat=fadd_s(mhat,dl); \
       _Pragma("unroll") for(int r=0;r<16;++r){P0[r]=fsub_s(P0[r],dl);P1[r]=fsub_s(P1[r],dl);} \
       _Pragma("unroll") for(int r=0;r<16;++r)negm[r]=-mhat; asm volatile("":"+v"(negm)); } \
     _Pragma("unroll") for(int r=0;r<16;++r)P0[r]=__builtin_amdgcn_exp2f(P0[r]); }while(0)
-  #define RESC() do{ if(resc){ asm volatile("s_waitcnt lgkmcnt(0)":::"memory"); \
+  #define RESC() do{ if(!FIXR && resc){ asm volatile("s_waitcnt lgkmcnt(0)":::"memory"); \
       _Pragma("unroll") for(int d_=0;d_<2;++d_) _Pragma("unroll") for(int r=0;r<16;++r)o[d_][r]*=wsf[crow(r,hi)]; } }while(0)
   f32x16 pA0,pA1,pB0,pB1;
   int sl_prev=0,sl_cur=0,sl_next=SLOTB;
@@ -425,7 +429,7 @@
     VRD(7); SBAR(); GAPA(C1=__builtin_amdgcn_mfma_f32_32x32x16_bf16(kf[7],qr[3],C1,0,0,0),   P1[14],P1[15],0.f,0.f,       pw3[2]=PKW(P1,12),pw3[3]=PKW(P1,14), pw3); \
     l_reg+=sacc; \
     if(GK){DMA_K((t)+3,sl_cur);} if(GV){DMA_V((t)+1,sl_next);} \
-    { float a=MX3(C0[0],C0[1],C1[0]),b=MX3(C0[2],C0[3],C1[1]); a=MX3(a,C1[2],C1[3]); \
+    if constexpr(!FIXR) { float a=MX3(C0[0],C0[1],C1[0]),b=MX3(C0[2],C0[3],C1[1]); a=MX3(a,C1[2],C1[3]); \
       _Pragma("unroll") for(int r=4;r<16;r+=4){a=MX3(a,C0[r],C0[r+1]);b=MX3(b,C0[r+2],C0[r+3]);a=MX3(a,C1[r],C1[r+1]);b=MX3(b,C1[r+2],C1[r+3]);} \
       float rm=__builtin_fmaxf(a,b); { auto rr=__builtin_amdgcn_permlane32_swap(__float_as_uint(rm),__float_as_uint(rm),false,false); rm=__builtin_fmaxf(__uint_as_float(rr[0]),__uint_as_float(rr[1])); } \
       resc=false; \
@@ -470,7 +474,7 @@
   #undef STEP
   #undef ENDW
   {auto rr=__builtin_amdgcn_permlane32_swap(__float_as_uint(l_reg),__float_as_uint(l_reg),false,false);l_reg=__uint_as_float(rr[0])+__uint_as_float(rr[1]);}
-  l_reg+=__builtin_amdgcn_exp2f(sink2-mhat);
+  if constexpr(MODE==1) l_reg+=__builtin_amdgcn_exp2f(sink2-mhat);
   if(hi==0)wsf[32+r32]=l_reg;asm volatile("s_waitcnt lgkmcnt(0)":::"memory");
   float rli[16];
   #pragma unroll
@@ -514,7 +518,7 @@
 constexpr int DM = 1024, NCTX = 4096, NLAT = 32768, MROWS = NCTX + NLAT, INW = 2560, DEPTH = 4, LROWS = 4352;
 constexpr float EPS = 1e-6f, LOG2E = 1.4426950408889634f;
 constexpr size_t MiB = 1u << 20;
-constexpr size_t WS_ROPEC = 0, WS_ROPES = 4096, WS_BIAS2 = 8192, WS_SINK2 = 40960, WS_MOD = 65536;
+constexpr size_t WS_ROPEC = 0, WS_ROPES = 4096, WS_BIAS2 = 8192, WS_SINK2 = 40960, WS_MREF = 41984, WS_BAR = 49152, WS_MOD = 65536;
 constexpr size_t WS_WIN = 2 * MiB, WS_WOUT = 22 * MiB, WS_SSQ = 30 * MiB, WS_KC = 33 * MiB, WS_VC = 35 * MiB, WS_KL = 38 * MiB, WS_VL = 56 * MiB;
 constexpr size_t WS_UY = 74 * MiB, WS_QO = 146 * MiB, WS_Z = 218 * MiB, WS_END = 290 * MiB;
 constexpr int LDS_BYTES = 147456;
@@ -543,8 +547,8 @@
 
 struct Args { const float* in[16]; float* out; unsigned char* ws; int ph_lo, ph_hi; };
 
-__device__ __forceinline__ void phase_prologue(const Args& A, LAS unsigned char* lds) {
-    const int tid = opq_tid(), lane = tid & 63, wave = __builtin_amdgcn_readfirstlane(tid >> 6), G = gridDim.x;
+__device__ __forceinline__ void phase_prologue(const Args& A, LAS unsigned char* lds, const int wave_s) {
+    const int tid = opq_tid(wave_s), lane = tid & 63, wave = __builtin_amdgcn_readfirstlane(tid >> 6), G = gridDim.x;
     unsigned char* ws = A.ws;
     const float *c = A.in[4], *c_ctx = A.in[5], *w_mod = A.in[6], *b_mod = A.in[7], *w_in = A.in[10], *w_out = A.in[13], *sink = A.in[14], *nab = A.in[15];
     {
@@ -587,15 +591,23 @@
         for (int i = tid; i < 1024; i += NWAVES * 64) { const int pos = i >> 4, p = i & 15; const float inv = powf(10000.0f, -(float)p / 16.0f); const float ang = (float)pos * inv; rc[i] = cosf(ang); rs[i] = sinf(ang); }
         for (int i = tid; i < 16 * 465; i += NWAVES * 64) b2[i] = nab[i] * LOG2E;
         if (tid < 16) s2[tid] = sink[tid] * LOG2E;
-    }
-}
-
-__device__ __forceinline__ void phase_rows(const Args& A, int l) {
-    const int tid = opq_tid(), lane = tid & 63, wave = __builtin_amdgcn_readfirstlane(tid >> 6), G = gridDim.x;
+        if (wave == 0) {
+            float bm = 0.f; for (int i = lane; i < 16 * 465; i += 64) bm = fmaxf(bm, nab[i] * LOG2E);
+#pragma unroll
+            for (int o = 1; o < 64; o <<= 1) bm = fmaxf(bm, __shfl_xor(bm, o));
+            for (int l = 0; l < DEPTH; ++l) { float mq = fabsf(A.in[11][l * 64 + lane]), mk = fabsf(A.in[12][l * 64 + lane]);
+#pragma unroll
+                for (int o = 1; o < 64; o <<= 1) { mq = fmaxf(mq, __shfl_xor(mq, o)); mk = fmaxf(mk, __shfl_xor(mk, o)); }
+                if (lane == 0) ((float*)(ws + WS_MREF))[l] = 8.0f * LOG2E * mq * mk * 1.01f + 0.05f + ((l % 3) == 2 ? bm : 0.f); } }
+    }
+}
+
+__device__ __forceinline__ void phase_rows(const Args& A, int l, const int wave_s) {
+    const int tid = opq_tid(wave_s), lane = tid & 63, wave = __builtin_amdgcn_readfirstlane(tid >> 6), G = gridDim.x;
     unsigned char* ws = A.ws;
     const float* MOD = (const float*)(ws + WS_MOD);
     const float* norm_pre = A.in[8]; const float* norm_post = A.in[9];
-    bf16* UY = (bf16*)(ws + WS_UY); const float* SSQ = (const float*)(ws + WS_SSQ);
+    bf16* UY = (bf16*)(ws + WS_UY); const bf16* YB = (const bf16*)(ws + WS_QO); const float* SSQ = (const float*)(ws + WS_SSQ);
     if (l < DEPTH) {
         const float* ck = A.in[2]; const float* cv = A.in[3]; bf16* KL = (bf16*)(ws + WS_KL); bf16* VL = (bf16*)(ws + WS_VL);
         for (int i = blockIdx.x * (NWAVES * 64) + tid; i < 8 * 256 * 64; i += G * NWAVES * 64) { const int b = i >> 14, r = i & 16383;
@@ -621,7 +633,7 @@
         for (int j = 0; j < 4; ++j) h[j] = *(const f32x4*)(hsrc + lane * 4 + 256 * j);
         if (l > 0) { v2u y[4];
 #pragma unroll
-            for (int j = 0; j < 4; ++j) y[j] = *(const v2u*)(UY + (size_t)row * DM + lane * 4 + 256 * j);
+            for (int j = 0; j < 4; ++j) y[j] = *(const v2u*)(YB + (size_t)row * DM + lane * 4 + 256 * j);
             float s = lane < 16 ? SSQ[(size_t)row * 16 + lane] : 0.f; s = wave_sum(s);
             const float r = __builtin_amdgcn_rsqf(s * (1.0f / DM) + EPS);
 #pragma unroll
@@ -637,12 +649,12 @@
 }
 
 template <int MODE>
-__device__ __forceinline__ void phase_attn(const Args& A, int l, char* lds) {
+__device__ __forceinline__ void phase_attn(const Args& A, int l, char* lds, const int wave_s) {
     using abf = attn_body::bf16;
-    unsigned char* ws = A.ws; const int G = gridDim.x, bx = opq_s(blockIdx.x), tid = opq_tid();
+    unsigned char* ws = A.ws; const int G = gridDim.x, bx = opq_s(blockIdx.x);
     const abf* QO = (const abf*)(ws + WS_QO); const abf* Z = (const abf*)(ws + WS_Z);
     const abf* KL = (const abf*)(ws + WS_KL); const abf* VL = (const abf*)(ws + WS_VL); const abf* KC = (const abf*)(ws + WS_KC); const abf* VC = (const abf*)(ws + WS_VC);
-    const float* sink2 = (const float*)(ws + WS_SINK2); const float* bias2 = (const float*)(ws + WS_BIAS2);
+    const float* sink2 = (const float*)(ws + WS_SINK2); const float* bias2 = (const float*)(ws + WS_BIAS2); const float mref = ((const float*)(ws + WS_MREF))[l];
     for (int i = 0;; ++i) {
         int U;
         if (G == 256) { if (i >= 9) break; U = (i < 8) ? ((bx & 7) * 256 + i * 32 + (bx >> 3)) : 2048 + bx; }
@@ -653,45 +665,74 @@
             if (MODE == 0) { NT = 68; ltok0 = 0; }
             else if (MODE == 1) { NT = 12; ltok0 = min(max(q0 - 128, 0), 4096 - 512); }
             else { NT = 16; ltok0 = 64 * min(max(4 * qb - 4, 0), 52);
-                if (tid < 465) ((LAS float*)((LAS char*)lds + attn_body::LDS_BIAS))[tid] = bias2[h * 465 + tid]; }
+                const int tid = opq_tid(wave_s); if (tid < 465) ((LAS float*)((LAS char*)lds + attn_body::LDS_BIAS))[tid] = bias2[h * 465 + tid]; }
             const float sk = (MODE == 1) ? sink2[h] : -INFINITY;
-            attn_body::attn_unit<8, MODE>(QO + qoff, KL + koff, VL + koff, (abf*)(ws + WS_QO) + qoff, Z + qoff, NT, 256 + ltok0, q0, ltok0, sk, lds);
+            attn_body::attn_unit<8, MODE>(QO + qoff, KL + koff, VL + koff, (abf*)(ws + WS_UY) + qoff, Z + qoff, NT, 256 + ltok0, q0, ltok0, sk, mref, lds, wave_s);
         } else { const int uc = U - 2048, bc = uc >> 4, h = uc & 15, kvh = h >> 2;
             const size_t qoff = ((size_t)bc * 256) * DM + h * 64; const size_t koff = (size_t)bc * 256 * 256 + kvh * 64;
             const float sk = (MODE == 1) ? sink2[h] : -INFINITY;
-            attn_body::attn_unit<8, MODE>(QO + qoff, KC + koff, VC + koff, (abf*)(ws + WS_QO) + qoff, Z + qoff, 4, 0, 0, 0, sk, lds);
+            attn_body::attn_unit<8, MODE>(QO + qoff, KC + koff, VC + koff, (abf*)(ws + WS_UY) + qoff, Z + qoff, 4, 0, 0, 0, sk, mref, lds, wave_s);
         }
     }
 }
 
+__device__ __forceinline__ void grid_bar(unsigned* ctr, unsigned target, int wave_s) {
+    asm volatile("s_waitcnt vmcnt(0) lgkmcnt(0)" ::: "memory");
+    __syncthreads();
+    if (opq_tid(wave_s) == 0) {
+        __builtin_amdgcn_fence(__ATOMIC_RELEASE, "agent");
+        asm volatile("s_waitcnt vmcnt(0)" ::: "memory");
+        __hip_atomic_fetch_add(ctr, 1u, __ATOMIC_RELAXED, __HIP_MEMORY_SCOPE_AGENT);
+        while (__hip_atomic_load(ctr, __ATOMIC_RELAXED, __HIP_MEMORY_SCOPE_AGENT) < target) __builtin_amdgcn_s_sleep(1);
+        __builtin_amdgcn_fence(__ATOMIC_ACQUIRE, "agent");
+        asm volatile("s_waitcnt vmcnt(0)" ::: "memory");
+    }
+    __syncthreads();
+}
 constexpr int N_PHASES = 18;
+#ifndef PROBE_REP
+#define PROBE_REP 0
+#endif
+__device__ __forceinline__ int probe_reps(int ph) {
+    if (PROBE_REP == 0) return 1;
+    if (ph == 0) return (PROBE_REP & 1) ? 2 : 1;
+    if (ph == N_PHASES - 1) return 1;
+    const int l = (ph - 1) >> 2, sub = (ph - 1) & 3;
+    if (sub == 0) return (l == 0 && (PROBE_REP & 2)) ? 2 : 1;
+    if (sub == 1) return (PROBE_REP & 4) ? 2 : 1;
+    if (sub == 2) return ((l % 3) == 0) ? ((PROBE_REP & 8) ? 2 : 1) : ((PROBE_REP & 16) ? 2 : 1);
+    return (PROBE_REP & 32) ? 2 : 1;
+}
 __global__ void __launch_bounds__(NWAVES * 64, 2) fwd_kernel(Args args) {
     extern __shared__ __attribute__((aligned(16))) unsigned char lds[];
-    cg::grid_group grid = cg::this_grid();
+    const int wave_s = __builtin_amdgcn_readfirstlane((int)threadIdx.x >> 6);
+    if (args.ph_lo < 0) { cg::this_grid().sync(); }
     unsigned char* ws = args.ws;
     for (int ph = args.ph_lo; ph < args.ph_hi; ++ph) {
-        if (ph == 0) phase_prologue(args, (LAS unsigned char*)lds);
-        else if (ph == N_PHASES - 1) phase_rows(args, DEPTH);
+      for (int rep_ = 0; rep_ < probe_reps(ph); ++rep_) {
+        if (ph == 0) phase_prologue(args, (LAS unsigned char*)lds, wave_s);
+        else if (ph == N_PHASES - 1) phase_rows(args, DEPTH, wave_s);
         else { const int l = (ph - 1) >> 2, sub = (ph - 1) & 3;
-            if (sub == 0) phase_rows(args, l);
+            if (sub == 0) phase_rows(args, l, wave_s);
             else if (sub == 1) {
                 pg8::Gemm g{(const pg8::bf16_t*)(ws + WS_UY), (const pg8::bf16_t*)(ws + WS_WIN) + (size_t)l * INW * DM, MROWS, INW, DM};
                 pg8::StaticOrder S; S.init(MROWS, INW, (int)gridDim.x, opq_s((int)blockIdx.x));
                 pg8::EpiIn E{(pg8::bf16_t*)(ws + WS_QO), (pg8::bf16_t*)(ws + WS_Z), (pg8::bf16_t*)(ws + WS_KL), (pg8::bf16_t*)(ws + WS_VL), (pg8::bf16_t*)(ws + WS_KC), (pg8::bf16_t*)(ws + WS_VC),
                              args.out + (size_t)MROWS * DM, args.out + (size_t)MROWS * DM + (size_t)16 * DEPTH * 256 * 256,
                              args.in[11] + l * 64, args.in[12] + l * 64, (const float*)(ws + WS_ROPEC), (const float*)(ws + WS_ROPES), (l % 3) != 2, l, attn_body::C2};
-                pg8::gemm_phase<pg8::EpiIn, pg8::StaticOrder, PG8_ALIGN, PG8_SP2>((PG8_LAS unsigned char*)lds, g, S, E);
+                pg8::gemm_phase<pg8::EpiIn, pg8::StaticOrder, PG8_ALIGN, PG8_SP2>((PG8_LAS unsigned char*)lds, g, S, E, wave_s);
             } else if (sub == 2) {
                 const int kind = l % 3;
-                if (kind == 0) phase_attn<0>(args, l, (char*)lds); else if (kind == 1) phase_attn<1>(args, l, (char*)lds); else phase_attn<2>(args, l, (char*)lds);
+                if (kind == 0) phase_attn<0>(args, l, (char*)lds, wave_s); else if (kind == 1) phase_attn<1>(args, l, (char*)lds, wave_s); else phase_attn<2>(args, l, (char*)lds, wave_s);
             } else {
-                pg8::Gemm g{(const pg8::bf16_t*)(ws + WS_QO), (const pg8::bf16_t*)(ws + WS_WOUT) + (size_t)l * DM * DM, MROWS, DM, DM};
+                pg8::Gemm g{(const pg8::bf16_t*)(ws + WS_UY), (const pg8::bf16_t*)(ws + WS_WOUT) + (size_t)l * DM * DM, MROWS, DM, DM};
                 pg8::StaticOrder S; S.init(MROWS, DM, (int)gridDim.x, opq_s((int)blockIdx.x));
-                pg8::EpiOut E{(pg8::bf16_t*)(ws + WS_UY), (float*)(ws + WS_SSQ)};
-                pg8::gemm_phase<pg8::EpiOut, pg8::StaticOrder, PG8_ALIGN, PG8_SP2>((PG8_LAS unsigned char*)lds, g, S, E);
+                pg8::EpiOut E{(pg8::bf16_t*)(ws + WS_QO), (float*)(ws + WS_SSQ)};
+                pg8::gemm_phase<pg8::EpiOut, pg8::StaticOrder, PG8_ALIGN, PG8_SP2>((PG8_LAS unsigned char*)lds, g, S, E, wave_s);
             }
         }
-        if (ph + 1 < args.ph_hi) grid.sync();
+      }
+        if (ph + 1 < args.ph_hi) grid_bar((unsigned*)(ws + WS_BAR), (unsigned)gridDim.x * (unsigned)(ph - args.ph_lo + 1), wave_s);
     }
 }
 
@@ -715,6 +756,7 @@
     a.out = (float*)d_out; a.ws = (unsigned char*)d_ws;
 #if ONE_LAUNCH
     a.ph_lo = 0; a.ph_hi = N_PHASES;
+    if (hipMemsetAsync((unsigned char*)d_ws + WS_BAR, 0, 256, stream) != hipSuccess) { fprintf(stderr, "kernel_launch: memset failed\n"); return; }
     void* kargs[] = {&a};
     hipError_t e = hipLaunchCooperativeKernel((const void*)fwd_kernel, dim3(grid), dim3(NWAVES * 64), kargs, LDS_BYTES, stream);
     if (e != hipSuccess) fprintf(stderr, "cooperative launch failed: %s (grid %d)\n", hipGetErrorString(e), grid);
```
